# Kernel optimization log

Hardware: AMD Instinct MI355X
Metric: run time of the kernel (lower is better)

Reference implementation:

```python
"""One inference step of a hybrid streaming encoder trunk (DEPTH layers) for two request groups sharing one set of weights.

Per layer (pre-RMSNorm, plain residual adds):
  xn = RMSNorm(x)
  z  = xn @ w_in   (single combined projection; columns split among all mixers and the merge gates)
  branch A: gated linear attention (GLA, 4 heads, dk=DK, dv=DV, low-rank data-dependent decay, per-token causal)
  branch B: short gated convolution  B * conv3(C * h)  (depthwise width-3, causal)
  branch C: cross-attention (4 heads) into 256 memory tokens
  each branch -> own D_MODEL-wide projection, merged by per-channel sigmoid gates from xn, then one output projection
  x = x + w_out(merge);  x = x + SwiGLU(RMSNorm(x))
Final RMSNorm on the trunk output.

Inputs:
  x_prompt (BATCH, SEQ, D_MODEL), x_sample (DEC_BATCH, DEC_SEQ, D_MODEL)
  state_gla   (DEPTH, DEC_BATCH, GLA_HEADS, GLA_DK, GLA_DV)  carried GLA matrix state
  cache_conv  (DEPTH, DEC_BATCH, CONV_K-1, CONV_W)          last 2 conv input rows (C*h)
  cache_mem_k (DEPTH, DEC_BATCH, N_MEM, XA_HEADS, XA_DH)     memory keys
  cache_mem_v (DEPTH, DEC_BATCH, N_MEM, XA_HEADS, XA_DH)     memory values
  mem_prompt  (BATCH, N_MEM, D_MODEL)
Output tuple:
  (y_prompt (BATCH, SEQ, D_MODEL),
   y_sample (DEC_BATCH, DEC_SEQ, D_MODEL),
   state_gla_prompt   (DEPTH, BATCH, GLA_HEADS, GLA_DK, GLA_DV),
   cache_conv_prompt  (DEPTH, BATCH, CONV_K-1, CONV_W),
   cache_mem_k_prompt (DEPTH, BATCH, N_MEM, XA_HEADS, XA_DH),
   cache_mem_v_prompt (DEPTH, BATCH, N_MEM, XA_HEADS, XA_DH),
   state_gla_sample   (DEPTH, DEC_BATCH, GLA_HEADS, GLA_DK, GLA_DV),
   cache_conv_sample  (DEPTH, DEC_BATCH, CONV_K-1, CONV_W))
"""
import jax, jax.numpy as jnp
from jax import lax
import numpy as np

D_MODEL = 4096
BATCH = 2
SEQ = 8192
DEPTH = 1
DEC_BATCH = 32
DEC_SEQ = 64

CHUNK = 64
GLA_BLOCK = CHUNK // 4
GLA_HEADS = 4
GLA_K = D_MODEL // 4
GLA_V = D_MODEL // 2
GLA_DK = GLA_K // GLA_HEADS
GLA_DV = GLA_V // GLA_HEADS
GATE_RANK = 16
GATE_NORM = 16.0
CONV_W = D_MODEL // 4
CONV_K = 3
XA_HEADS = 4
XA_W = D_MODEL // 4
XA_DH = XA_W // XA_HEADS
N_MEM = 256
D_FF = ((8 * D_MODEL + 3 * 256 - 1) // (3 * 256)) * 256
N_BRANCH = 3
IN_COLS = 2 * GLA_K + 2 * GLA_V + GATE_RANK + 3 * CONV_W + XA_W + N_BRANCH * D_MODEL
EPS = 1e-6


def _rmsnorm(x, g):
    xf = x.astype(jnp.float32)
    y = xf * lax.rsqrt(jnp.mean(xf * xf, axis=-1, keepdims=True) + EPS)
    return (y * g.astype(jnp.float32)).astype(x.dtype)


def _gla(q, k, v, log_a, s0):
    """Exact GLA recurrence S_t = diag(a_t) S_{t-1} + k_t v_t^T, o_t = q_t^T S_t, in blocks of GLA_BLOCK.
    q,k,log_a: (B,T,H,DK); v: (B,T,H,DV); s0: (B,H,DK,DV). Returns o (B,T,H,DV), S_T (float32)."""
    B, T, H, _ = q.shape
    DV = v.shape[-1]
    pad = (-T) % GLA_BLOCK
    nb = (T + pad) // GLA_BLOCK

    def blk(a):
        a = jnp.pad(a.astype(jnp.float32), ((0, 0), (0, pad), (0, 0), (0, 0)))
        return jnp.moveaxis(a.reshape(B, nb, GLA_BLOCK, H, a.shape[-1]), 1, 0)

    qb, kb, vb, gb = blk(q), blk(k), blk(v), blk(log_a)
    b = jnp.cumsum(gb, axis=2)
    b_last = b[:, :, -1]
    q_in = qb * jnp.exp(b)
    k_in = kb * jnp.exp(-b)
    k_out = kb * jnp.exp(b_last[:, :, None] - b)
    mask = jnp.tril(jnp.ones((GLA_BLOCK, GLA_BLOCK), dtype=bool))
    scores = jnp.where(mask, jnp.einsum('nbthk,nbshk->nbhts', q_in, k_in), 0.0)
    o_intra = jnp.einsum('nbhts,nbshv->nbthv', scores, vb)

    def step(S, inp):
        qi, ko, vv, bl = inp
        o = jnp.einsum('bthk,bhkv->bthv', qi, S)
        S = jnp.exp(bl)[..., None] * S + jnp.einsum('bshk,bshv->bhkv', ko, vv)
        return S, o

    S, o_inter = lax.scan(step, s0.astype(jnp.float32), (q_in, k_out, vb, b_last))
    o = jnp.moveaxis(o_intra + o_inter, 0, 1).reshape(B, T + pad, H, DV)[:, :T]
    return o.astype(v.dtype), S


def _mem_kv(mem, g_mem, w_mem_kv):
    B, M, _ = mem.shape
    k, v = jnp.split(_rmsnorm(mem, g_mem) @ w_mem_kv, 2, axis=-1)
    return k.reshape(B, M, XA_HEADS, XA_DH), v.reshape(B, M, XA_HEADS, XA_DH)


def _layer(x, s0, buf, mem_k, mem_v, g_mix, w_in, w_a2, b_a, g_gla_out, w_gla_o, w_conv, w_conv_o,
           w_xa_o, b_merge, w_out, g_ffn, w_ffn_gate, w_ffn_up, w_ffn_down):
    B, T, _ = x.shape
    xn = _rmsnorm(x, g_mix)
    z = xn @ w_in
    sizes = (GLA_K, GLA_K, GLA_V, GATE_RANK, GLA_V, CONV_W, CONV_W, CONV_W, XA_W, D_MODEL, D_MODEL, D_MODEL)
    q, k, v, a_lr, r, cb, cc, ch, xq, m0, m1, m2 = jnp.split(z, list(np.cumsum(sizes)[:-1]), axis=-1)

    q = q.reshape(B, T, GLA_HEADS, GLA_DK) * (GLA_DK ** -0.5)
    k = k.reshape(B, T, GLA_HEADS, GLA_DK)
    v = v.reshape(B, T, GLA_HEADS, GLA_DV)
    log_a = (jax.nn.log_sigmoid((a_lr @ w_a2 + b_a).astype(jnp.float32)) / GATE_NORM).reshape(B, T, GLA_HEADS, GLA_DK)
    o, s_new = _gla(q, k, v, log_a, s0)
    o = _rmsnorm(o, g_gla_out).reshape(B, T, GLA_V) * jax.nn.silu(r)
    y_gla = o @ w_gla_o

    u = cc * ch
    full = jnp.concatenate([buf.astype(u.dtype), u], axis=1)
    conv = sum(full[:, j:j + T] * w_conv[j] for j in range(CONV_K))
    new_buf = full[:, -(CONV_K - 1):]
    y_conv = (cb * conv) @ w_conv_o

    xq = xq.reshape(B, T, XA_HEADS, XA_DH)
    s = jnp.einsum('bthd,bmhd->bhtm', xq, mem_k).astype(jnp.float32) * (XA_DH ** -0.5)
    p = jax.nn.softmax(s, axis=-1).astype(x.dtype)
    y_xa = jnp.einsum('bhtm,bmhd->bthd', p, mem_v).reshape(B, T, XA_W) @ w_xa_o

    mixed = (jax.nn.sigmoid(m0 + b_merge[0]) * y_gla + jax.nn.sigmoid(m1 + b_merge[1]) * y_conv
             + jax.nn.sigmoid(m2 + b_merge[2]) * y_xa)
    x = x + mixed @ w_out

    hn = _rmsnorm(x, g_ffn)
    x = x + (jax.nn.silu(hn @ w_ffn_gate) * (hn @ w_ffn_up)) @ w_ffn_down
    return x, s_new.astype(s0.dtype), new_buf.astype(buf.dtype)


def setup_inputs(seed: int = 0) -> dict:
    key = jax.random.key(seed)
    ks = jax.random.split(key, 32)
    f32 = jnp.float32
    nrm = lambda k, shape, s: jax.random.normal(k, shape, f32) * s
    gain = lambda k, shape: 1.0 + 0.02 * jax.random.normal(k, shape, f32)
    L = DEPTH
    return {
        "x_prompt": nrm(ks[0], (BATCH, SEQ, D_MODEL), 1.0),
        "x_sample": nrm(ks[1], (DEC_BATCH, DEC_SEQ, D_MODEL), 1.0),
        "state_gla": nrm(ks[2], (L, DEC_BATCH, GLA_HEADS, GLA_DK, GLA_DV), 1.0),
        "cache_conv": nrm(ks[3], (L, DEC_BATCH, CONV_K - 1, CONV_W), 1.0),
        "cache_mem_k": nrm(ks[4], (L, DEC_BATCH, N_MEM, XA_HEADS, XA_DH), 1.0),
        "cache_mem_v": nrm(ks[5], (L, DEC_BATCH, N_MEM, XA_HEADS, XA_DH), 1.0),
        "mem_prompt": nrm(ks[6], (BATCH, N_MEM, D_MODEL), 1.0),
        "g_mix": gain(ks[7], (L, D_MODEL)),
        "w_in": nrm(ks[8], (L, D_MODEL, IN_COLS), D_MODEL ** -0.5),
        "w_a2": nrm(ks[9], (L, GATE_RANK, GLA_K), GATE_RANK ** -0.5),
        "b_a": nrm(ks[10], (L, GLA_K), 0.1),
        "g_gla_out": gain(ks[11], (L, GLA_DV)),
        "w_gla_o": nrm(ks[12], (L, GLA_V, D_MODEL), GLA_V ** -0.5),
        "w_conv": nrm(ks[13], (L, CONV_K, CONV_W), CONV_K ** -0.5),
        "w_conv_o": nrm(ks[14], (L, CONV_W, D_MODEL), CONV_W ** -0.5),
        "w_xa_o": nrm(ks[15], (L, XA_W, D_MODEL), XA_W ** -0.5),
        "g_mem": gain(ks[16], (L, D_MODEL)),
        "w_mem_kv": nrm(ks[17], (L, D_MODEL, 2 * XA_W), D_MODEL ** -0.5),
        "b_merge": nrm(ks[18], (L, N_BRANCH, D_MODEL), 0.1),
        "w_out": nrm(ks[19], (L, D_MODEL, D_MODEL), D_MODEL ** -0.5),
        "g_ffn": gain(ks[20], (L, D_MODEL)),
        "w_ffn_gate": nrm(ks[21], (L, D_MODEL, D_FF), D_MODEL ** -0.5),
        "w_ffn_up": nrm(ks[22], (L, D_MODEL, D_FF), D_MODEL ** -0.5),
        "w_ffn_down": nrm(ks[23], (L, D_FF, D_MODEL), D_FF ** -0.5),
        "g_final": gain(ks[24], (D_MODEL,)),
    }


def reference(x_prompt, x_sample, state_gla, cache_conv, cache_mem_k, cache_mem_v, mem_prompt,
              g_mix, w_in, w_a2, b_a, g_gla_out, w_gla_o, w_conv, w_conv_o, w_xa_o, g_mem, w_mem_kv,
              b_merge, w_out, g_ffn, w_ffn_gate, w_ffn_up, w_ffn_down, g_final):
    bp = x_prompt.shape[0]
    hp, hs = x_prompt, x_sample
    gla_p, conv_p, mk_p, mv_p, gla_s, conv_s = [], [], [], [], [], []
    for l in range(DEPTH):
        lw = (g_mix[l], w_in[l], w_a2[l], b_a[l], g_gla_out[l], w_gla_o[l], w_conv[l], w_conv_o[l],
              w_xa_o[l], b_merge[l], w_out[l], g_ffn[l], w_ffn_gate[l], w_ffn_up[l], w_ffn_down[l])
        mk, mv = _mem_kv(mem_prompt, g_mem[l], w_mem_kv[l])
        s0 = jnp.zeros((bp, GLA_HEADS, GLA_DK, GLA_DV), state_gla.dtype)
        buf0 = jnp.zeros((bp, CONV_K - 1, CONV_W), cache_conv.dtype)
        hp, sp, bufp = _layer(hp, s0, buf0, mk, mv, *lw)
        hs, ss, bufs = _layer(hs, state_gla[l], cache_conv[l], cache_mem_k[l], cache_mem_v[l], *lw)
        gla_p.append(sp); conv_p.append(bufp); mk_p.append(mk); mv_p.append(mv)
        gla_s.append(ss); conv_s.append(bufs)
    y_prompt = _rmsnorm(hp, g_final)
    y_sample = _rmsnorm(hs, g_final)
    return (y_prompt, y_sample, jnp.stack(gla_p), jnp.stack(conv_p), jnp.stack(mk_p), jnp.stack(mv_p),
            jnp.stack(gla_s), jnp.stack(conv_s))
```

## Files before the change

### kernel.hip

```cpp
#include <hip/hip_runtime.h>
#include <cstdio>
#include <cstdint>

namespace pg8 {
#define PG8_LAS __attribute__((address_space(3)))
typedef unsigned short bf16_t;
typedef short bf16x8 __attribute__((ext_vector_type(8)));
typedef float f32x4 __attribute__((ext_vector_type(4)));
typedef unsigned u32x4 __attribute__((ext_vector_type(4)));
constexpr int BM = 256, BK = 64, HALF = 128, HTB = HALF * BK * 2  , STAGE_BYTES = 8 * HTB, NXCD = 8, WGM = 8;

__host__ __device__ __forceinline__ int lds_byte(int r, int c) { const int st = (r >> 4) * 2 + (c >> 5), rr = r & 15, cc = c & 31, ob = rr * 64 + cc * 2; return st * 1024 + (ob ^ (((ob >> 9) & 1) << 5)); }
__host__ __device__ __forceinline__ void stage_rc(int b, int& R, int& C) { const int st = b / 1024, sb = b % 1024, swz = sb ^ (((sb >> 9) & 1) << 5); R = (st >> 1) * 16 + swz / 64; C = (st & 1) * 32 + (swz % 64) / 2; }
__host__ __device__ __forceinline__ int perm32(int rho) { const int n = rho >> 4, i = rho & 15; return 8 * (i >> 2) + 4 * n + (i & 3); }

struct Unit { int pm, pn; };
struct Gemm { const bf16_t* A; const bf16_t* Bt; int M, N, K; };

struct StaticOrder {
    int nM, nN, nwg, G, c;
    __host__ __device__ void init(int M, int N, int G_, int c_) { nM = M / BM; nN = N / BM; nwg = nM * nN; G = G_; c = c_; }
    __host__ __device__ bool next(int i, Unit& u) const {
        const long L = (long)i * G + c; if (L >= nwg || c < 0) return false;
        int wgid = (int)L; { const int q = nwg / NXCD, r = nwg % NXCD, xcd = wgid % NXCD, off = wgid / NXCD; wgid = (xcd < r ? xcd * (q + 1) : r * (q + 1) + (xcd - r) * q) + off; }
        const int nig = WGM * nN, gid = wgid / nig, fm = gid * WGM, gsz = (nM - fm) < WGM ? (nM - fm) : WGM;
        u.pm = fm + ((wgid % nig) % gsz); u.pn = (wgid % nig) / gsz; return true;
    }
    __device__ __forceinline__ void a_ready(const Unit&) const {}
    __device__ __forceinline__ void done(const Unit&) const {}
};

typedef __bf16 bf16x2_t __attribute__((ext_vector_type(2)));
typedef float f32x2_t __attribute__((ext_vector_type(2)));
__device__ __forceinline__ unsigned cvt_pk_bf16(float lo, float hi) { const f32x2_t f = {lo, hi}; const bf16x2_t b = __builtin_convertvector(f, bf16x2_t); return __builtin_bit_cast(unsigned, b); }

template <class Epi, class Sched, bool ALIGN_EPI = false, bool SP2 = false>
__device__ __forceinline__ void gemm_phase(PG8_LAS unsigned char* lds, const Gemm g, const Sched& S, const Epi& E) {
    int tid_ = threadIdx.x; asm volatile("" : "+v"(tid_)); const int tid = tid_, wid = __builtin_amdgcn_readfirstlane(tid >> 6), lane = tid & 63, wr = wid >> 2, wc = wid & 3, fr = lane & 15, fq = lane >> 4;
    const int K = g.K, nt = K / BK;
    unsigned voffA[2], voffB[2];
#pragma unroll
    for (int i = 0; i < 2; ++i) { int R, C; stage_rc(tid * 16 + i * 8192, R, C); const int Rb = Epi::PERM ? ((R & ~31) + perm32(R & 31)) : R;
        voffA[i] = (unsigned)(R * K + C) * 2u; voffB[i] = (unsigned)(Rb * K + C) * 2u; }
    const size_t kstep = (size_t)(BK * 2);
    const size_t hstep = (size_t)HALF * K * 2;
    const size_t tstep = 2 * hstep;
    const unsigned ldsw = (unsigned)wid * 1024u;
    const int aoff = lds_byte(wr * 64 + fr, fq * 8), boff = lds_byte(wc * 32 + fr, fq * 8);
#define PG8_SA(b, h) (((b) * 2 + (h)) * HTB)
#define PG8_SB(b, h) ((4 + (b) * 2 + (h)) * HTB)
#define PG8_STAGE(bufoff, gbase, voff) do { _Pragma("unroll") for (int _i = 0; _i < 2; ++_i) \
        __builtin_amdgcn_global_load_lds((const unsigned*)((const char*)(gbase) + (voff)[_i]), (PG8_LAS unsigned*)(lds + (bufoff) + ldsw + _i * 8192), 16, 0, 0); } while (0)
#define PG8_LDA(dst, b, h) do { _Pragma("unroll") for (int m = 0; m < 4; ++m) _Pragma("unroll") for (int k = 0; k < 2; ++k) dst[m][k] = *(const PG8_LAS bf16x8*)(lds + PG8_SA(b, h) + aoff + m * 2048 + k * 1024); } while (0)
#define PG8_LDB(dst, b, h) do { _Pragma("unroll") for (int n = 0; n < 2; ++n) _Pragma("unroll") for (int k = 0; k < 2; ++k) dst[n][k] = *(const PG8_LAS bf16x8*)(lds + PG8_SB(b, h) + boff + n * 2048 + k * 1024); } while (0)
#define PG8_MMA(ai, bj, At, Bt) do { __builtin_amdgcn_s_setprio(1); _Pragma("unroll") for (int m = 0; m < 4; ++m) _Pragma("unroll") for (int n = 0; n < 2; ++n) _Pragma("unroll") for (int k = 0; k < 2; ++k) \
        acc[ai][bj][m][n] = __builtin_amdgcn_mfma_f32_16x16x32_bf16(Bt[n][k], At[m][k], acc[ai][bj][m][n], 0, 0, 0); __builtin_amdgcn_s_setprio(0); } while (0)
#define PG8_WAIT_V(n) asm volatile("s_waitcnt vmcnt(" #n ")" ::: "memory")
#define PG8_WAIT_L(n) asm volatile("s_waitcnt lgkmcnt(" #n ")" ::: "memory")
#define PG8_BAR __builtin_amdgcn_s_barrier()
#define PG8_SCHED __builtin_amdgcn_sched_barrier(0)
    Unit cur, nxt; int ui = 0;
    if (!S.next(0, cur)) return;
    f32x4 acc[2][2][4][2];
#pragma unroll
    for (int a = 0; a < 2; ++a)
#pragma unroll
        for (int b = 0; b < 2; ++b)
#pragma unroll
            for (int m = 0; m < 4; ++m)
#pragma unroll
                for (int n = 0; n < 2; ++n) acc[a][b][m][n] = (f32x4){0.f, 0.f, 0.f, 0.f};
    bf16x8 At[4][2], B0[2][2], B1[2][2];
    const char* cA = (const char*)g.A + (size_t)cur.pm * tstep; const char* cB = (const char*)g.Bt + (size_t)cur.pn * tstep;
    S.a_ready(cur);
    if constexpr (SP2) {
        PG8_STAGE(PG8_SB(0, 0), cB, voffB); PG8_STAGE(PG8_SB(0, 1), cB + hstep, voffB); PG8_STAGE(PG8_SA(0, 0), cA, voffA); PG8_STAGE(PG8_SA(0, 1), cA + hstep, voffA);
        if (wr == 1) PG8_BAR;
        PG8_WAIT_V(2); PG8_BAR;
        PG8_STAGE(PG8_SB(1, 0), cB + kstep, voffB); PG8_STAGE(PG8_SA(1, 0), cA + kstep, voffA); PG8_STAGE(PG8_SB(1, 1), cB + hstep + kstep, voffB);
        PG8_WAIT_V(6); PG8_BAR;
    } else {
        PG8_STAGE(PG8_SB(0, 0), cB, voffB); PG8_STAGE(PG8_SA(0, 0), cA, voffA); PG8_STAGE(PG8_SB(0, 1), cB + hstep, voffB); PG8_STAGE(PG8_SA(0, 1), cA + hstep, voffA);
        if (wr == 1) PG8_BAR;
        PG8_WAIT_V(4); PG8_BAR;
        PG8_STAGE(PG8_SB(1, 0), cB + kstep, voffB); PG8_STAGE(PG8_SA(1, 0), cA + kstep, voffA); PG8_STAGE(PG8_SB(1, 1), cB + hstep + kstep, voffB);
        PG8_WAIT_V(6); PG8_BAR;
    }
    for (;;) {
        const bool has_next = S.next(ui + 1, nxt);
        const char* nA = has_next ? (const char*)g.A + (size_t)nxt.pm * tstep : cA; const char* nB = has_next ? (const char*)g.Bt + (size_t)nxt.pn * tstep : cB;
        for (int t = 0; t < nt; t += 2) {
            const bool last = (t == nt - 2);
            const char* a1 = cA + (size_t)(t + 1) * kstep;
            const char* a2 = last ? nA : cA + (size_t)(t + 2) * kstep; const char* b2 = last ? nB : cB + (size_t)(t + 2) * kstep;
            const char* a3 = a2 + kstep; const char* b3 = b2 + kstep;
            if (last && has_next) S.a_ready(nxt);
            if constexpr (Epi::KHOOK) { if (t == 32 || t == 48) E.khook(acc, cur, t == 32 ? 0 : 1, wr, wc, fr, fq); }
            if constexpr (SP2) {
            PG8_LDB(B0, 0, 0); PG8_LDB(B1, 0, 1); PG8_SCHED; PG8_LDA(At, 0, 0); PG8_STAGE(PG8_SA(1, 1), a1 + hstep, voffA);
            PG8_WAIT_V(8); PG8_WAIT_L(0); PG8_BAR; PG8_MMA(0, 0, At, B0); PG8_MMA(0, 1, At, B1); PG8_BAR; PG8_SCHED;
            PG8_LDA(At, 0, 1); PG8_STAGE(PG8_SB(0, 0), b2, voffB); PG8_STAGE(PG8_SB(0, 1), b2 + hstep, voffB); PG8_STAGE(PG8_SA(0, 0), a2, voffA);
            PG8_WAIT_V(8); PG8_WAIT_L(0); PG8_BAR; PG8_MMA(1, 0, At, B0); PG8_MMA(1, 1, At, B1); PG8_BAR; PG8_SCHED;
            PG8_LDB(B0, 1, 0); PG8_LDB(B1, 1, 1); PG8_SCHED; PG8_LDA(At, 1, 0); PG8_STAGE(PG8_SA(0, 1), a2 + hstep, voffA);
            PG8_WAIT_V(8); PG8_WAIT_L(0); PG8_BAR; PG8_MMA(0, 0, At, B0); PG8_MMA(0, 1, At, B1); PG8_BAR; PG8_SCHED;
            PG8_LDA(At, 1, 1); PG8_STAGE(PG8_SB(1, 0), b3, voffB); PG8_STAGE(PG8_SB(1, 1), b3 + hstep, voffB); PG8_STAGE(PG8_SA(1, 0), a3, voffA);
            PG8_WAIT_V(8); PG8_WAIT_L(0); PG8_BAR; PG8_MMA(1, 0, At, B0); PG8_MMA(1, 1, At, B1); PG8_BAR; PG8_SCHED;
            } else {
            PG8_LDB(B0, 0, 0); PG8_SCHED; PG8_LDA(At, 0, 0); PG8_STAGE(PG8_SA(1, 1), a1 + hstep, voffA);
            PG8_WAIT_L(8); PG8_BAR; PG8_WAIT_L(0); PG8_MMA(0, 0, At, B0); PG8_BAR; PG8_SCHED;
            PG8_LDB(B1, 0, 1); PG8_STAGE(PG8_SB(0, 0), b2, voffB);
            PG8_BAR; PG8_WAIT_L(0); PG8_MMA(0, 1, At, B1); PG8_BAR;
            PG8_LDA(At, 0, 1); PG8_STAGE(PG8_SA(0, 0), a2, voffA);
            PG8_BAR; PG8_WAIT_L(0); PG8_MMA(1, 0, At, B0); PG8_BAR; PG8_SCHED;
            PG8_STAGE(PG8_SB(0, 1), b2 + hstep, voffB);
            PG8_WAIT_V(6); PG8_BAR; PG8_MMA(1, 1, At, B1); PG8_BAR;
            PG8_LDB(B0, 1, 0); PG8_SCHED; PG8_LDA(At, 1, 0); PG8_STAGE(PG8_SA(0, 1), a2 + hstep, voffA);
            PG8_WAIT_L(8); PG8_BAR; PG8_WAIT_L(0); PG8_MMA(0, 0, At, B0); PG8_BAR; PG8_SCHED;
            PG8_LDB(B1, 1, 1); PG8_STAGE(PG8_SB(1, 0), b3, voffB);
            PG8_BAR; PG8_WAIT_L(0); PG8_MMA(0, 1, At, B1); PG8_BAR;
            PG8_LDA(At, 1, 1); PG8_STAGE(PG8_SA(1, 0), a3, voffA);
            PG8_BAR; PG8_WAIT_L(0); PG8_MMA(1, 0, At, B0); PG8_BAR; PG8_SCHED;
            PG8_STAGE(PG8_SB(1, 1), b3 + hstep, voffB);
            PG8_WAIT_V(6); PG8_BAR; PG8_MMA(1, 1, At, B1); PG8_BAR;
            }
        }
        if constexpr (ALIGN_EPI) { if (wr == 0) PG8_BAR; }
        E(acc, cur, wr, wc, fr, fq); S.done(cur);
        if (!has_next) break;
#pragma unroll
        for (int a = 0; a < 2; ++a)
#pragma unroll
            for (int b = 0; b < 2; ++b)
#pragma unroll
                for (int m = 0; m < 4; ++m)
#pragma unroll
                    for (int n = 0; n < 2; ++n) acc[a][b][m][n] = (f32x4){0.f, 0.f, 0.f, 0.f};
        cur = nxt; cA = nA; cB = nB; ++ui;
        if constexpr (ALIGN_EPI) { if (wr == 1) PG8_BAR; }
    }
    PG8_WAIT_V(0);
    if constexpr (!ALIGN_EPI) { if (wr == 0) PG8_BAR; }
    PG8_BAR;
#undef PG8_SA
#undef PG8_SB
#undef PG8_STAGE
#undef PG8_LDA
#undef PG8_LDB
#undef PG8_MMA
#undef PG8_WAIT_V
#undef PG8_WAIT_L
#undef PG8_BAR
#undef PG8_SCHED
}
}

constexpr int NWAVES = 8, NTHR = NWAVES * 64;
constexpr int DM = 4096, TP = 2 * 8192, TS = 32 * 64, T = TP + TS;
constexpr int SEQP = 8192, NCHK = T / 64, NCHK_P = TP / 64;
constexpr int GK = 1024, GV = 2048, DK = 256, DV = 512, NH = 4, RANK = 16;
constexpr int CW = 1024, XW = 1024, XDH = 256, NMEM = 256, DFF = 11008;
constexpr int IN_COLS = 22544;
constexpr int ZS_LD = 10240, G_LD = 12288;
constexpr int ZQ = 0, ZK = 1024, ZV = 2048, ZR = 4096, ZCB = 6144, ZCC = 7168, ZCH = 8192, ZXQ = 9216;
constexpr int NIN_T = 22784;
constexpr int NGU_T = 22016;
constexpr float EPS = 1e-6f;
constexpr size_t O_Y = 0, O_SGP = 75497472, O_CCP = 76546048, O_MKP = 76550144, O_MVP = 77074432, O_SGS = 77598720, O_CCS = 94375936;
constexpr size_t MiB = 1u << 20;
constexpr size_t WS_CTL = 0, CTL_ZERO_BYTES = 1 * MiB;
constexpr size_t WS_RA = 1 * MiB;
constexpr size_t WS_DS0 = WS_RA, WS_DSS = WS_RA + 128 * MiB;
constexpr size_t WS_WBR = 180 * MiB, WS_WOUT = 212 * MiB, WS_WKV = 244 * MiB;
constexpr size_t WS_ZS = 260 * MiB;
constexpr size_t WS_MIX = WS_ZS, WS_HN = WS_ZS + 144 * MiB;
constexpr size_t WS_GATES = 620 * MiB;
constexpr size_t WS_DS1 = 1052 * MiB;
constexpr size_t WS_MKV = 1180 * MiB;
constexpr size_t WS_ALR = 1214 * MiB, WS_MEMN = 1216 * MiB, WS_AOUT = 1220 * MiB, WS_WDN = 1222 * MiB, WS_END = 1308 * MiB;
constexpr size_t OY_XN = 0, OY_BR = (size_t)T * DM * 2;

constexpr int CW_BAR = 4096;
constexpr int RING_BYTES = 131072, LDSCTL_OFF = RING_BYTES, MISC_OFF = LDSCTL_OFF + 320, LDS_BYTES = 147456;

#define GAS __attribute__((address_space(1)))
#define LAS __attribute__((address_space(3)))
typedef unsigned short bf16;
typedef unsigned v4u __attribute__((ext_vector_type(4)));
typedef unsigned v2u __attribute__((ext_vector_type(2)));
typedef float f32x4 __attribute__((ext_vector_type(4)));
#define LDS_WAIT() asm volatile("s_waitcnt lgkmcnt(0)" ::: "memory")
#define VM_WAIT() asm volatile("s_waitcnt vmcnt(0)" ::: "memory")
__device__ __forceinline__ float bf_lo(unsigned w) { return __uint_as_float(w << 16); }
__device__ __forceinline__ float bf_hi(unsigned w) { return __uint_as_float(w & 0xffff0000u); }
__device__ __forceinline__ float bf1(bf16 b) { return __uint_as_float(((unsigned)b) << 16); }
__device__ __forceinline__ unsigned pk2(float lo, float hi) { return pg8::cvt_pk_bf16(lo, hi); }
__device__ __forceinline__ bf16 f2bf1(float f) { return (bf16)(pg8::cvt_pk_bf16(f, 0.f) & 0xffffu); }
__device__ __forceinline__ void unpack8(const v4u w, float (&f)[8]) { f[0] = bf_lo(w.x); f[1] = bf_hi(w.x); f[2] = bf_lo(w.y); f[3] = bf_hi(w.y); f[4] = bf_lo(w.z); f[5] = bf_hi(w.z); f[6] = bf_lo(w.w); f[7] = bf_hi(w.w); }
__device__ __forceinline__ v4u pack8(const float (&f)[8]) { v4u w; w.x = pk2(f[0], f[1]); w.y = pk2(f[2], f[3]); w.z = pk2(f[4], f[5]); w.w = pk2(f[6], f[7]); return w; }
__device__ __forceinline__ float sigmoidf_(float x) { return __builtin_amdgcn_rcpf(1.f + __expf(-x)); }
__device__ __forceinline__ float wave_sum(float v) {
#pragma unroll
    for (int o = 1; o < 64; o <<= 1) v += __shfl_xor(v, o);
    return v;
}
__device__ __forceinline__ float wave_max(float v) {
#pragma unroll
    for (int o = 1; o < 64; o <<= 1) v = fmaxf(v, __shfl_xor(v, o));
    return v;
}

#define XB_TMO      128
#define XB_XCNT(j)  (256  + 64 * (j))
#define XB_XSUB(j)  (1280 + 64 * (j))
#define XB_XGEN(j)  (2304 + 64 * (j))
#define XB_TOP      3328
#define XB_TOPGEN   3392
#define XCD_BAR_WORDS 3456
#define XB_SPIN_CAP (1u << 22)
__device__ __forceinline__ unsigned xb_ld(unsigned* p)              { return __hip_atomic_load(p, __ATOMIC_RELAXED, __HIP_MEMORY_SCOPE_AGENT); }
__device__ __forceinline__ unsigned xb_add(unsigned* p, unsigned v) { return __hip_atomic_fetch_add(p, v, __ATOMIC_RELAXED, __HIP_MEMORY_SCOPE_AGENT); }
__device__ __forceinline__ unsigned xb_xcc_id() { return (unsigned)__builtin_amdgcn_s_getreg((3 << 11) | 20) & 0xFu; }
#define XB_SPIN(cond, bar) do { unsigned _sp = 0; while (cond) { __builtin_amdgcn_s_sleep(1); \
    if ((++_sp & 255u) == 0u) { if (xb_ld(&(bar)[XB_TMO])) break; if (_sp > XB_SPIN_CAP) { atomicAdd(&(bar)[XB_TMO], 1u); break; } } } } while (0)
struct XcdBarrier { unsigned* bar; unsigned x; volatile LAS unsigned* st; };
__device__ __forceinline__ XcdBarrier xcd_barrier_post(unsigned* bar, volatile LAS unsigned* st) {
    XcdBarrier b; b.bar = bar; b.x = xb_xcc_id(); b.st = st;
    if (threadIdx.x == 0) (void)xb_add(&bar[XB_XCNT(b.x)], 1u);
    return b;
}
__device__ __forceinline__ void xcd_barrier_complete(unsigned* bar, unsigned x, unsigned& nloc, unsigned& nx) {
    const unsigned G = gridDim.x * gridDim.y * gridDim.z;
    unsigned sum, cnt, mine, sp = 0u;
    for (;;) {
        sum = 0u; cnt = 0u; mine = 0u;
#pragma unroll
        for (unsigned j = 0; j < 16; ++j) { const unsigned c = xb_ld(&bar[XB_XCNT(j)]); sum += c; cnt += (c > 0u) ? 1u : 0u; mine = (j == x) ? c : mine; }
        if (sum == G) break;
        __builtin_amdgcn_s_sleep(1);
        if ((++sp & 255u) == 0u) { if (xb_ld(&bar[XB_TMO])) break; if (sp > XB_SPIN_CAP) { atomicAdd(&bar[XB_TMO], 1u); break; } }
    }
    nloc = mine > 0u ? mine : 1u; nx = cnt > 0u ? cnt : 1u;
}
__device__ __forceinline__ void xcd_barrier(const XcdBarrier& b) {
    asm volatile("s_waitcnt vmcnt(0)" ::: "memory");
    __syncthreads();
    if (threadIdx.x == 0) {
        unsigned* bar = b.bar;
        __builtin_amdgcn_s_waitcnt(0);
        unsigned nloc = b.st[0], nx = b.st[1];
        if (nloc == 0u) { xcd_barrier_complete(bar, b.x, nloc, nx); b.st[0] = nloc; b.st[1] = nx; }
        const unsigned old = xb_add(&bar[XB_XSUB(b.x)], 1u);
        const unsigned gen = old / nloc;
        if (old + 1u == (gen + 1u) * nloc) {
            __builtin_amdgcn_fence(__ATOMIC_RELEASE, "agent");
            asm volatile("s_waitcnt vmcnt(0)" ::: "memory");
            const unsigned og = xb_add(&bar[XB_TOP], 1u);
            const unsigned tg = og / nx;
            if (og + 1u == (tg + 1u) * nx) xb_add(&bar[XB_TOPGEN], 1u);
            else XB_SPIN(xb_ld(&bar[XB_TOPGEN]) == tg, bar);
            __builtin_amdgcn_fence(__ATOMIC_ACQUIRE, "agent");
            xb_add(&bar[XB_XGEN(b.x)], 1u);
            asm volatile("s_waitcnt vmcnt(0)" ::: "memory");
        } else {
            XB_SPIN(xb_ld(&bar[XB_XGEN(b.x)]) == gen, bar);
            __builtin_amdgcn_fence(__ATOMIC_ACQUIRE, "agent");
            asm volatile("s_waitcnt vmcnt(0)" ::: "memory");
        }
    }
    __syncthreads();
}

struct Frame {
    LAS unsigned char* lds;
    int wave, vcu, G;
    const float* in[25];
    float* out; unsigned char* ws;
};
enum InIdx { I_XP = 0, I_XS, I_SGLA, I_CCONV, I_CMK, I_CMV, I_MEMP, I_GMIX, I_WIN, I_WA2, I_BA, I_GGLA, I_WGLAO, I_WCONV, I_WCONVO, I_WXAO, I_GMEM, I_WMEMKV, I_BMERGE, I_WOUT, I_GFFN, I_WFG, I_WFU, I_WFD, I_GFINAL };

__device__ __forceinline__ const float* xrow_ptr(const Frame& F, int row) { return row < TP ? F.in[I_XP] + (size_t)row * DM : F.in[I_XS] + (size_t)(row - TP) * DM; }
__device__ __forceinline__ void chunk_seq(int ci, int& seq, int& cis) { if (ci < NCHK_P) { seq = ci >> 7; cis = ci & 127; } else { seq = 2 + (ci - NCHK_P); cis = 0; } }
__device__ __forceinline__ bf16* slot_ptr(const Frame& F, int ci, int h) {
    if (ci < 128) return (bf16*)(F.ws + WS_DS0) + ((size_t)(ci * NH + h) << 17);
    if (ci < 256) return (bf16*)(F.ws + WS_DS1) + ((size_t)((ci - 128) * NH + h) << 17);
    return (bf16*)(F.ws + WS_DSS) + ((size_t)((ci - 256) * NH + h) << 17);
}

__device__ __forceinline__ void tr_item(const float* Wp, size_t ldw, int nvalid, float scale, bf16* WTp, size_t ldt, LAS float* scr, int lane) {
    const int n = lane & 31;
#pragma unroll 8
    for (int i = 0; i < 32; ++i) { const int kk = 2 * i + (lane >> 5); scr[kk * 33 + n] = (n < nvalid) ? Wp[(size_t)kk * ldw + n] * scale : 0.f; }
    LDS_WAIT(); asm volatile("" ::: "memory");
    const int c = lane & 7;
#pragma unroll
    for (int j = 0; j < 4; ++j) { const int nn = (lane >> 3) + 8 * j; const LAS float* s = scr + (8 * c) * 33 + nn;
        v4u o; o.x = pk2(s[0 * 33], s[1 * 33]); o.y = pk2(s[2 * 33], s[3 * 33]); o.z = pk2(s[4 * 33], s[5 * 33]); o.w = pk2(s[6 * 33], s[7 * 33]);
        *(v4u*)(WTp + (size_t)nn * ldt + 8 * c) = o; }
    LDS_WAIT(); asm volatile("" ::: "memory");
}
__device__ __forceinline__ void rms_row_to_bf16(const float* xrow, const float* g, bf16* orow, int lane) {
    const f32x4* xr = (const f32x4*)xrow + lane; const f32x4* gr = (const f32x4*)g + lane;
    f32x4 v[16]; float s = 0.f;
#pragma unroll
    for (int j = 0; j < 16; ++j) { v[j] = xr[64 * j]; s += (v[j].x * v[j].x + v[j].y * v[j].y) + (v[j].z * v[j].z + v[j].w * v[j].w); }
    const float rstd = rsqrtf(wave_sum(s) * (1.f / DM) + EPS);
    v2u* o8 = (v2u*)orow + lane;
#pragma unroll
    for (int j = 0; j < 16; ++j) { const f32x4 gg = gr[64 * j]; v2u w; w.x = pk2(v[j].x * rstd * gg.x, v[j].y * rstd * gg.y); w.y = pk2(v[j].z * rstd * gg.z, v[j].w * rstd * gg.w); o8[64 * j] = w; }
}

namespace pg8 {
struct EpiZ {
    static constexpr bool PERM = true, KHOOK = false;
    bf16_t* zs; float* alr; bf16_t* gates; const float* bmerge;
    __device__ __forceinline__ void operator()(const f32x4 (&acc)[2][2][4][2], const Unit& u, int wr, int wc, int fr, int fq) const {
        const int row0 = u.pm * BM + wr * 64 + fr;
        if (u.pn < 40) {
            const int col0 = u.pn * BM + wc * 32 + 8 * fq;
#pragma unroll
            for (int ai = 0; ai < 2; ++ai)
#pragma unroll
                for (int m = 0; m < 4; ++m) { bf16_t* rowp = zs + (size_t)(row0 + ai * HALF + m * 16) * ZS_LD + col0;
#pragma unroll
                    for (int bj = 0; bj < 2; ++bj) { const f32x4 v0 = acc[ai][bj][m][0], v1 = acc[ai][bj][m][1];
                        u32x4 w; w.x = cvt_pk_bf16(v0[0], v0[1]); w.y = cvt_pk_bf16(v0[2], v0[3]); w.z = cvt_pk_bf16(v1[0], v1[1]); w.w = cvt_pk_bf16(v1[2], v1[3]);
                        *(u32x4*)(rowp + bj * HALF) = w; } }
        } else if (u.pn == 40) {
            if (wc == 0 && fq < 2) {
#pragma unroll
                for (int ai = 0; ai < 2; ++ai)
#pragma unroll
                    for (int m = 0; m < 4; ++m) { float* rp = alr + (size_t)(row0 + ai * HALF + m * 16) * RANK + 8 * fq;
                        *(f32x4*)rp = acc[ai][0][m][0]; *(f32x4*)(rp + 4) = acc[ai][0][m][1]; }
            }
        } else {
            const int col0 = (u.pn - 41) * BM + wc * 32 + 8 * fq;
            f32x4 bv[2][2];
#pragma unroll
            for (int bj = 0; bj < 2; ++bj)
#pragma unroll
                for (int n = 0; n < 2; ++n) bv[bj][n] = *(const f32x4*)(bmerge + col0 + bj * HALF + 4 * n);
#pragma unroll
            for (int ai = 0; ai < 2; ++ai)
#pragma unroll
                for (int m = 0; m < 4; ++m) { bf16_t* rowp = gates + (size_t)(row0 + ai * HALF + m * 16) * G_LD + col0;
#pragma unroll
                    for (int bj = 0; bj < 2; ++bj) { f32x4 v0 = acc[ai][bj][m][0] + bv[bj][0], v1 = acc[ai][bj][m][1] + bv[bj][1];
#pragma unroll
                        for (int j = 0; j < 4; ++j) { v0[j] = sigmoidf_(v0[j]); v1[j] = sigmoidf_(v1[j]); }
                        u32x4 w; w.x = cvt_pk_bf16(v0[0], v0[1]); w.y = cvt_pk_bf16(v0[2], v0[3]); w.z = cvt_pk_bf16(v1[0], v1[1]); w.w = cvt_pk_bf16(v1[2], v1[3]);
                        *(u32x4*)(rowp + bj * HALF) = w; } }
        }
    }
};
struct EpiKV {
    static constexpr bool PERM = true, KHOOK = false;
    float* outk; float* outv; bf16_t* mkv;
    __device__ __forceinline__ void operator()(const f32x4 (&acc)[2][2][4][2], const Unit& u, int wr, int wc, int fr, int fq) const {
        const int row0 = u.pm * BM + wr * 64 + fr, col0 = u.pn * BM + wc * 32 + 8 * fq;
        float* ob = col0 < 1024 ? outk + col0 : outv + (col0 - 1024);
#pragma unroll
        for (int ai = 0; ai < 2; ++ai)
#pragma unroll
            for (int m = 0; m < 4; ++m) { const int row = row0 + ai * HALF + m * 16;
#pragma unroll
                for (int bj = 0; bj < 2; ++bj) { const f32x4 v0 = acc[ai][bj][m][0], v1 = acc[ai][bj][m][1];
                    float* op = ob + (size_t)row * 1024 + bj * HALF; *(f32x4*)op = v0; *(f32x4*)(op + 4) = v1;
                    u32x4 w; w.x = cvt_pk_bf16(v0[0], v0[1]); w.y = cvt_pk_bf16(v0[2], v0[3]); w.z = cvt_pk_bf16(v1[0], v1[1]); w.w = cvt_pk_bf16(v1[2], v1[3]);
                    *(u32x4*)(mkv + (size_t)row * 2048 + col0 + bj * HALF) = w; } }
    }
};
struct EpiMix {
    static constexpr bool PERM = true, KHOOK = true;
    const bf16_t* gates; bf16_t* mixed;
    __device__ __forceinline__ void khook(f32x4 (&acc)[2][2][4][2], const Unit& u, int seg, int wr, int wc, int fr, int fq) const {
        const unsigned char* gb0 = (const unsigned char*)gates + ((size_t)(u.pm * BM + wr * 64) * G_LD + seg * DM + u.pn * BM + wc * 32) * 2;
        const unsigned lo = (unsigned)(fr * G_LD + 8 * fq) * 2u;
#pragma unroll
        for (int ai = 0; ai < 2; ++ai)
#pragma unroll
            for (int m = 0; m < 4; ++m) {
                u32x4 ga[2], gb[2];
#pragma unroll
                for (int bj = 0; bj < 2; ++bj) { const unsigned char* p = gb0 + (size_t)((ai * HALF + m * 16) * G_LD + bj * HALF) * 2; ga[bj] = *(const u32x4*)(p + lo); gb[bj] = *(const u32x4*)(p + DM * 2 + lo); }
#pragma unroll
                for (int bj = 0; bj < 2; ++bj) { float a[8], b[8]; unpack8(ga[bj], a); unpack8(gb[bj], b);
#pragma unroll
                    for (int j = 0; j < 4; ++j) { acc[ai][bj][m][0][j] *= a[j] * __builtin_amdgcn_rcpf(fmaxf(b[j], 1e-30f)); acc[ai][bj][m][1][j] *= a[4 + j] * __builtin_amdgcn_rcpf(fmaxf(b[4 + j], 1e-30f)); } }
                __builtin_amdgcn_sched_barrier(0);
            }
    }
    __device__ __forceinline__ void operator()(const f32x4 (&acc)[2][2][4][2], const Unit& u, int wr, int wc, int fr, int fq) const {
        const int row0 = u.pm * BM + wr * 64 + fr, col0 = u.pn * BM + wc * 32 + 8 * fq;
#pragma unroll
        for (int ai = 0; ai < 2; ++ai)
#pragma unroll
            for (int m = 0; m < 4; ++m) { const size_t row = (size_t)(row0 + ai * HALF + m * 16);
#pragma unroll
                for (int bj = 0; bj < 2; ++bj) { float g[8]; unpack8(*(const u32x4*)(gates + row * G_LD + 2 * DM + col0 + bj * HALF), g);
                    const f32x4 v0 = acc[ai][bj][m][0], v1 = acc[ai][bj][m][1];
                    u32x4 w; w.x = cvt_pk_bf16(v0[0] * g[0], v0[1] * g[1]); w.y = cvt_pk_bf16(v0[2] * g[2], v0[3] * g[3]); w.z = cvt_pk_bf16(v1[0] * g[4], v1[1] * g[5]); w.w = cvt_pk_bf16(v1[2] * g[6], v1[3] * g[7]);
                    *(u32x4*)(mixed + row * DM + col0 + bj * HALF) = w; } }
    }
};
struct EpiX1 {
    static constexpr bool PERM = false, KHOOK = false;
    const float* xp; const float* xs; float* out;
    __device__ __forceinline__ void operator()(const f32x4 (&acc)[2][2][4][2], const Unit& u, int wr, int wc, int fr, int fq) const {
        const int row0 = u.pm * BM + wr * 64 + fr, col0 = u.pn * BM + wc * 32 + 4 * fq;
#pragma unroll
        for (int ai = 0; ai < 2; ++ai)
#pragma unroll
            for (int m = 0; m < 4; ++m) { const int row = row0 + ai * HALF + m * 16; const float* xr = (row < TP ? xp + (size_t)row * DM : xs + (size_t)(row - TP) * DM) + col0; float* orow = out + (size_t)row * DM + col0;
#pragma unroll
                for (int bj = 0; bj < 2; ++bj)
#pragma unroll
                    for (int n = 0; n < 2; ++n) *(f32x4*)(orow + bj * HALF + n * 16) = *(const f32x4*)(xr + bj * HALF + n * 16) + acc[ai][bj][m][n]; }
    }
};
struct EpiGU {
    static constexpr bool PERM = true, KHOOK = false;
    bf16_t* h;
    __device__ __forceinline__ void operator()(const f32x4 (&acc)[2][2][4][2], const Unit& u, int wr, int wc, int fr, int fq) const {
        const int row0 = u.pm * BM + wr * 64 + fr, col0 = u.pn * HALF + wc * 32 + 8 * fq;
#pragma unroll
        for (int ai = 0; ai < 2; ++ai)
#pragma unroll
            for (int m = 0; m < 4; ++m) { float o[8];
#pragma unroll
                for (int n = 0; n < 2; ++n)
#pragma unroll
                    for (int j = 0; j < 4; ++j) { const float gt = acc[ai][0][m][n][j], up = acc[ai][1][m][n][j]; o[4 * n + j] = gt * sigmoidf_(gt) * up; }
                u32x4 w; w.x = cvt_pk_bf16(o[0], o[1]); w.y = cvt_pk_bf16(o[2], o[3]); w.z = cvt_pk_bf16(o[4], o[5]); w.w = cvt_pk_bf16(o[6], o[7]);
                *(u32x4*)(h + (size_t)(row0 + ai * HALF + m * 16) * DFF + col0) = w; }
    }
};
struct EpiDown {
    static constexpr bool PERM = false, KHOOK = false;
    float* out;
    __device__ __forceinline__ void operator()(const f32x4 (&acc)[2][2][4][2], const Unit& u, int wr, int wc, int fr, int fq) const {
        const int row0 = u.pm * BM + wr * 64 + fr, col0 = u.pn * BM + wc * 32 + 4 * fq;
#pragma unroll
        for (int ai = 0; ai < 2; ++ai)
#pragma unroll
            for (int m = 0; m < 4; ++m) { float* orow = out + (size_t)(row0 + ai * HALF + m * 16) * DM + col0;
#pragma unroll
                for (int bj = 0; bj < 2; ++bj)
#pragma unroll
                    for (int n = 0; n < 2; ++n) { f32x4* p = (f32x4*)(orow + bj * HALF + n * 16); *p = *p + acc[ai][bj][m][n]; } }
    }
};
struct KvOrder {
    int c;
    __device__ bool next(int i, Unit& u) const { if (i != 0 || c < 0 || c >= 16) return false; u.pm = c >> 3; u.pn = c & 7; return true; }
    __device__ __forceinline__ void a_ready(const Unit&) const {}
    __device__ __forceinline__ void done(const Unit&) const {}
};
}

__device__ __forceinline__ v4u ldg16(const unsigned char* ubase, unsigned off) { return *(const v4u*)(ubase + off); }
__device__ __forceinline__ void stg16(unsigned char* ubase, unsigned off, v4u v) { *(v4u*)(ubase + off) = v; }
__device__ __forceinline__ void win_map(int drow, int& src, int& nvalid, float& scale) {
    nvalid = 32; scale = 1.f;
    if (drow < 4096) { src = drow; if (drow < 1024) scale = 0.0625f; }
    else if (drow < 10240) { src = drow + 16; if (drow >= ZXQ) scale = 0.0625f; }
    else if (drow == 10240) { src = 4096; nvalid = 16; }
    else if (drow < 10496) { src = 0; nvalid = 0; }
    else src = drow - 240;
}
__device__ __forceinline__ void ph0_prologue(Frame& F) {
    int tid_ = threadIdx.x; asm volatile("" : "+v"(tid_)); const int tid = tid_, lane = tid & 63; (void)lane;
    LAS float* scr = (LAS float*)(F.lds + F.wave * 16384);
    const int gw = F.vcu * NWAVES + F.wave, NGW = F.G * NWAVES;
    bf16* Wint = (bf16*)(F.ws + WS_RA); bf16* Wbr = (bf16*)(F.ws + WS_WBR); bf16* Wout = (bf16*)(F.ws + WS_WOUT); bf16* Wkv = (bf16*)(F.ws + WS_WKV);
    constexpr int I_IN = (NIN_T / 32) * 64, I_GLA = 128 * 32, I_CV = 128 * 16, I_XA = 128 * 16, I_OUT = 128 * 64, I_KV = 64 * 64;
    constexpr int NITEMS = I_IN + I_GLA + I_CV + I_XA + I_OUT + I_KV;
    for (int it = gw; it < NITEMS; it += NGW) {
        int r = it;
        if (r < I_IN) { const int nb = r >> 6, kb = r & 63; int src, nv; float sc; win_map(nb * 32, src, nv, sc);
            tr_item(F.in[I_WIN] + (size_t)(kb * 64) * IN_COLS + src, IN_COLS, nv, sc, Wint + (size_t)(nb * 32) * DM + kb * 64, DM, scr, lane); continue; } r -= I_IN;
        if (r < I_GLA) { const int nb = r >> 5, kb = r & 31;
            tr_item(F.in[I_WGLAO] + (size_t)(kb * 64) * DM + nb * 32, DM, 32, 1.f, Wbr + (size_t)(nb * 32) * DM + kb * 64, DM, scr, lane); continue; } r -= I_GLA;
        if (r < I_CV) { const int nb = r >> 4, kb = r & 15;
            tr_item(F.in[I_WCONVO] + (size_t)(kb * 64) * DM + nb * 32, DM, 32, 1.f, Wbr + (size_t)(nb * 32) * DM + 2048 + kb * 64, DM, scr, lane); continue; } r -= I_CV;
        if (r < I_XA) { const int nb = r >> 4, kb = r & 15;
            tr_item(F.in[I_WXAO] + (size_t)(kb * 64) * DM + nb * 32, DM, 32, 1.f, Wbr + (size_t)(nb * 32) * DM + 3072 + kb * 64, DM, scr, lane); continue; } r -= I_XA;
        if (r < I_OUT) { const int nb = r >> 6, kb = r & 63;
            tr_item(F.in[I_WOUT] + (size_t)(kb * 64) * DM + nb * 32, DM, 32, 1.f, Wout + (size_t)(nb * 32) * DM + kb * 64, DM, scr, lane); continue; } r -= I_OUT;
        { const int nb = r >> 6, kb = r & 63;
            tr_item(F.in[I_WMEMKV] + (size_t)(kb * 64) * 2048 + nb * 32, 2048, 32, 1.f, Wkv + (size_t)(nb * 32) * DM + kb * 64, DM, scr, lane); }
    }
    bf16* xn = (bf16*)((unsigned char*)F.out + OY_XN); bf16* memn = (bf16*)(F.ws + WS_MEMN);
    for (int m = gw; m < T + 512; m += NGW) {
        if (m < T) rms_row_to_bf16(xrow_ptr(F, m), F.in[I_GMIX], xn + (size_t)m * DM, lane);
        else rms_row_to_bf16(F.in[I_MEMP] + (size_t)(m - T) * DM, F.in[I_GMEM], memn + (size_t)(m - T) * DM, lane);
    }
    bf16* mkv = (bf16*)(F.ws + WS_MKV);
    const int gt = F.vcu * NTHR + tid, NGT = F.G * NTHR;
    for (int i = gt; i < 2 * 32 * 256 * 256; i += NGT) {
        const int which = i >> 21, rem = i & ((1 << 21) - 1), row = rem >> 8, c4 = rem & 255;
        const f32x4 v = *((const f32x4*)(F.in[which ? I_CMV : I_CMK]) + (size_t)row * 256 + c4);
        v2u w; w.x = pk2(v.x, v.y); w.y = pk2(v.z, v.w);
        *(v2u*)(mkv + (size_t)(512 + row) * 2048 + which * 1024 + c4 * 4) = w;
    }
}

__device__ __forceinline__ void ph_g0(Frame& F) {
    int tid_ = threadIdx.x; asm volatile("" : "+v"(tid_)); const int tid = tid_, lane = tid & 63; (void)lane;
    bf16* zs = (bf16*)(F.ws + WS_ZS); const float* alr = (const float*)(F.ws + WS_ALR); float* Aout = (float*)(F.ws + WS_AOUT);
    LAS float* alr_s = (LAS float*)F.lds; LAS float* tot = alr_s + 64 * 16;
    const int c = tid & 127, tg = tid >> 7;
    for (int unit = F.vcu; unit < NCHK * 8; unit += F.G) {
        const int ci = unit >> 3, ch = (unit & 7) * 128 + c;
        __syncthreads();
        if (tid < 256) *(LAS f32x4*)(alr_s + tid * 4) = *(const f32x4*)(alr + (size_t)ci * 64 * RANK + tid * 4);
        float w[16];
#pragma unroll
        for (int r = 0; r < 16; ++r) w[r] = F.in[I_WA2][r * GK + ch];
        const float ba = F.in[I_BA][ch];
        __syncthreads();
        float Bl[16]; float run = 0.f;
#pragma unroll
        for (int tt = 0; tt < 16; ++tt) { const LAS float* ar = alr_s + (tg * 16 + tt) * 16; float x = ba;
#pragma unroll
            for (int r = 0; r < 16; ++r) x += ar[r] * w[r];
            const float ls = fminf(x, 0.f) - log1pf(__expf(-fabsf(x)));
            run += ls * 0.0625f; Bl[tt] = run; }
        tot[tg * 128 + c] = run;
        __syncthreads();
        float off = 0.f, blast = 0.f;
#pragma unroll
        for (int g = 0; g < 4; ++g) { const float tv = tot[g * 128 + c]; blast += tv; if (g < tg) off += tv; }
#pragma unroll
        for (int tt = 0; tt < 16; ++tt) { const float B = Bl[tt] + off; const size_t row = (size_t)ci * 64 + tg * 16 + tt;
            bf16* qp = zs + row * ZS_LD + ZQ + ch; bf16* kp = zs + row * ZS_LD + ZK + ch;
            *qp = f2bf1(bf1(*qp) * __expf(B)); *kp = f2bf1(bf1(*kp) * __expf(-B)); }
        if (tg == 0) Aout[(size_t)ci * GK + ch] = __expf(blast);
    }
}
__device__ __forceinline__ void ph_conv(Frame& F) {
    int tid_ = threadIdx.x; asm volatile("" : "+v"(tid_)); const int tid = tid_, lane = tid & 63; (void)lane;
    const bf16* zs = (const bf16*)(F.ws + WS_ZS); bf16* br = (bf16*)((unsigned char*)F.out + OY_BR);
    const int gt = F.vcu * NTHR + tid, NGT = F.G * NTHR;
    for (int item = gt; item < T * 128; item += NGT) {
        const int row = item >> 7, c8 = (item & 127) * 8;
        int t, Tlen, sb; if (row < TP) { t = row & (SEQP - 1); Tlen = SEQP; sb = -1; } else { t = (row - TP) & 63; Tlen = 64; sb = (row - TP) >> 6; }
        float u[3][8];
#pragma unroll
        for (int d = 0; d < 3; ++d) {
            if (t - d >= 0) { float a[8], b[8]; unpack8(*(const v4u*)(zs + (size_t)(row - d) * ZS_LD + ZCC + c8), a); unpack8(*(const v4u*)(zs + (size_t)(row - d) * ZS_LD + ZCH + c8), b);
#pragma unroll
                for (int j = 0; j < 8; ++j) u[d][j] = a[j] * b[j]; }
            else if (sb >= 0) { const float* bp = F.in[I_CCONV] + ((size_t)sb * 2 + (t - d + 2)) * CW + c8;
#pragma unroll
                for (int j = 0; j < 8; ++j) u[d][j] = bp[j]; }
            else {
#pragma unroll
                for (int j = 0; j < 8; ++j) u[d][j] = 0.f; }
        }
        float cb[8], o[8]; unpack8(*(const v4u*)(zs + (size_t)row * ZS_LD + ZCB + c8), cb);
        const float* wc = F.in[I_WCONV] + c8;
#pragma unroll
        for (int j = 0; j < 8; ++j) o[j] = cb[j] * (u[2][j] * wc[j] + u[1][j] * wc[CW + j] + u[0][j] * wc[2 * CW + j]);
        *(v4u*)(br + (size_t)row * DM + 2048 + c8) = pack8(o);
        if (t >= Tlen - 2) { float* ob = (sb < 0) ? F.out + O_CCP + ((size_t)(row >> 13) * 2 + (t - (Tlen - 2))) * CW + c8 : F.out + O_CCS + ((size_t)sb * 2 + (t - (Tlen - 2))) * CW + c8;
#pragma unroll
            for (int j = 0; j < 8; ++j) ob[j] = u[0][j]; }
    }
}
__device__ __forceinline__ void ph_g1(Frame& F) {
    int tid_ = threadIdx.x; asm volatile("" : "+v"(tid_)); const int tid = tid_;
    LAS unsigned char* kin_s = F.lds; LAS unsigned char* v_s = F.lds + 32768;
    const int i = tid >> 5, j = tid & 31, dk0 = 16 * i;
    const unsigned kld = (unsigned)((tid >> 5) * (ZS_LD * 2) + (tid & 31) * 16), klds = (unsigned)((tid >> 5) * 512 + (tid & 31) * 16);
    const unsigned vld = (unsigned)((tid >> 6) * (ZS_LD * 2) + (tid & 63) * 16), vlds = (unsigned)((tid >> 6) * 1024 + (tid & 63) * 16);
    for (int unit = F.vcu; unit < NCHK * NH; unit += F.G) {
        const int ci = unit >> 2, h = unit & 3;
        const unsigned char* zc = F.ws + WS_ZS + (size_t)ci * 64 * ZS_LD * 2;
        __syncthreads();
#pragma unroll
        for (int q = 0; q < 4; ++q) *(LAS v4u*)(kin_s + klds + q * 16 * 512) = ldg16(zc + (ZK + h * DK) * 2, kld + q * 16 * ZS_LD * 2);
#pragma unroll
        for (int q = 0; q < 8; ++q) *(LAS v4u*)(v_s + vlds + q * 8 * 1024) = ldg16(zc + (ZV + h * DV) * 2, vld + q * 8 * ZS_LD * 2);
        __syncthreads();
        unsigned char* slot = (unsigned char*)slot_ptr(F, ci, h);
        const float* Ap = (const float*)(F.ws + WS_AOUT) + (size_t)ci * GK + h * DK;
#pragma unroll 1
        for (int pass = 0; pass < 4; ++pass) {
            const int dv0 = (pass >> 1) * 256 + 8 * j, dkk = dk0 + 8 * (pass & 1);
            float acc[8][8];
#pragma unroll
            for (int a = 0; a < 8; ++a)
#pragma unroll
                for (int b = 0; b < 8; ++b) acc[a][b] = 0.f;
#pragma unroll 2
            for (int s = 0; s < 64; ++s) {
                float k0[8], vv[8];
                unpack8(*(const LAS v4u*)(kin_s + s * 512 + dkk * 2), k0); unpack8(*(const LAS v4u*)(v_s + s * 1024 + dv0 * 2), vv);
#pragma unroll
                for (int a = 0; a < 8; ++a)
#pragma unroll
                    for (int b = 0; b < 8; ++b) acc[a][b] += k0[a] * vv[b];
            }
            const unsigned so = (unsigned)(dkk * DV + dv0) * 2u;
#pragma unroll
            for (int a = 0; a < 8; ++a) { const float A = Ap[dkk + a]; float o[8];
#pragma unroll
                for (int b = 0; b < 8; ++b) o[b] = acc[a][b] * A;
                stg16(slot, so + a * (DV * 2), pack8(o)); }
        }
    }
}
__device__ __forceinline__ void ph_xattn(Frame& F) {
    int tid_ = threadIdx.x; asm volatile("" : "+v"(tid_)); const int tid = tid_, lane = tid & 63;
    constexpr int XS = 528, MS = 272;
    LAS unsigned char* xq_s = F.lds; LAS unsigned char* mk_s = F.lds + 64 * XS; LAS float* P_s = (LAS float*)mk_s;
    const int i = F.wave, j = lane;
    const unsigned qld = (unsigned)((tid >> 5) * (ZS_LD * 2) + (tid & 31) * 16), qlds = (unsigned)((tid >> 5) * XS + (tid & 31) * 16);
    const unsigned mld = (unsigned)((tid >> 4) * 4096 + (tid & 15) * 16), mlds = (unsigned)((tid >> 4) * MS + (tid & 15) * 16);
    for (int unit = F.vcu; unit < NCHK * NH; unit += F.G) {
        const int ci = unit >> 2, h = unit & 3; int seq, cis; chunk_seq(ci, seq, cis);
        const unsigned char* zc = F.ws + WS_ZS + (size_t)ci * 64 * ZS_LD * 2 + (ZXQ + h * XDH) * 2;
        const unsigned char* kb = F.ws + WS_MKV + ((size_t)seq * 256 * 2048 + h * XDH) * 2; const unsigned char* vb = kb + 2048;
        __syncthreads();
#pragma unroll
        for (int q = 0; q < 4; ++q) *(LAS v4u*)(xq_s + qlds + q * 16 * XS) = ldg16(zc, qld + q * 16 * ZS_LD * 2);
        float sc[8][4];
#pragma unroll
        for (int a = 0; a < 8; ++a)
#pragma unroll
            for (int b = 0; b < 4; ++b) sc[a][b] = 0.f;
#pragma unroll 1
        for (int half = 0; half < 2; ++half) {
            __syncthreads();
#pragma unroll
            for (int q = 0; q < 8; ++q) *(LAS v4u*)(mk_s + mlds + q * 32 * MS) = ldg16(kb + half * 256, mld + q * 32 * 4096);
            __syncthreads();
#pragma unroll 1
            for (int d8 = 0; d8 < 16; ++d8) {
                float kk[4][8];
#pragma unroll
                for (int b = 0; b < 4; ++b) unpack8(*(const LAS v4u*)(mk_s + (4 * j + b) * MS + d8 * 16), kk[b]);
#pragma unroll
                for (int a = 0; a < 8; ++a) { float qq[8]; unpack8(*(const LAS v4u*)(xq_s + (8 * i + a) * XS + half * 256 + d8 * 16), qq);
#pragma unroll
                    for (int b = 0; b < 4; ++b)
#pragma unroll
                        for (int e = 0; e < 8; ++e) sc[a][b] += qq[e] * kk[b][e]; }
            }
        }
#pragma unroll
        for (int a = 0; a < 8; ++a) {
            float mx = fmaxf(fmaxf(sc[a][0], sc[a][1]), fmaxf(sc[a][2], sc[a][3])); mx = wave_max(mx);
            float sm = 0.f;
#pragma unroll
            for (int b = 0; b < 4; ++b) { sc[a][b] = __expf(sc[a][b] - mx); sm += sc[a][b]; }
            sm = wave_sum(sm); const float inv = 1.f / sm;
#pragma unroll
            for (int b = 0; b < 4; ++b) sc[a][b] *= inv;
        }
        __syncthreads();
#pragma unroll
        for (int a = 0; a < 8; ++a) *(LAS f32x4*)(P_s + (8 * i + a) * 256 + 4 * j) = (f32x4){sc[a][0], sc[a][1], sc[a][2], sc[a][3]};
        __syncthreads();
        float o[8][4];
#pragma unroll
        for (int a = 0; a < 8; ++a)
#pragma unroll
            for (int b = 0; b < 4; ++b) o[a][b] = 0.f;
        const unsigned vo = (unsigned)j * 8u;
#pragma unroll 2
        for (int m4 = 0; m4 < 64; ++m4) {
            float vv[4][4];
#pragma unroll
            for (int e = 0; e < 4; ++e) { const v2u w = *(const v2u*)(vb + (size_t)(4 * m4 + e) * 4096 + vo); vv[e][0] = bf_lo(w.x); vv[e][1] = bf_hi(w.x); vv[e][2] = bf_lo(w.y); vv[e][3] = bf_hi(w.y); }
#pragma unroll
            for (int a = 0; a < 8; ++a) { const f32x4 p = *(const LAS f32x4*)(P_s + (8 * i + a) * 256 + 4 * m4);
#pragma unroll
                for (int e = 0; e < 4; ++e)
#pragma unroll
                    for (int b = 0; b < 4; ++b) o[a][b] += p[e] * vv[e][b]; }
        }
        unsigned char* bp = (unsigned char*)F.out + OY_BR + ((size_t)ci * 64 + 8 * i) * (DM * 2) + (3072 + h * XDH) * 2;
#pragma unroll
        for (int a = 0; a < 8; ++a) { v2u w; w.x = pk2(o[a][0], o[a][1]); w.y = pk2(o[a][2], o[a][3]);
            *(v2u*)(bp + (size_t)a * (DM * 2) + vo) = w; }
    }
}
__device__ __forceinline__ void ph_g2(Frame& F) {
    int tid_ = threadIdx.x; asm volatile("" : "+v"(tid_)); const int tid = tid_, lane = tid & 63; (void)lane;
    const float* Aout = (const float*)(F.ws + WS_AOUT);
    const int gt = F.vcu * NTHR + tid, NGT = F.G * NTHR;
    for (int item = gt; item < 2 * NH * DK * 64; item += NGT) {
        const int dv8 = item & 63, dk = (item >> 6) & 255, h = (item >> 14) & 3, seq = item >> 16;
        float S[8];
#pragma unroll
        for (int e = 0; e < 8; ++e) S[e] = 0.f;
        for (int c = 0; c < 128; ++c) { const int ci = seq * 128 + c;
            v4u* sp = (v4u*)(slot_ptr(F, ci, h) + (size_t)dk * DV + dv8 * 8); float d[8]; unpack8(*sp, d); *sp = pack8(S);
            const float a = Aout[(size_t)ci * GK + h * DK + dk];
#pragma unroll
            for (int e = 0; e < 8; ++e) S[e] = a * S[e] + d[e]; }
        float* op = F.out + O_SGP + ((size_t)((seq * NH + h) * DK + dk)) * DV + dv8 * 8;
        *(f32x4*)op = (f32x4){S[0], S[1], S[2], S[3]}; *(f32x4*)(op + 4) = (f32x4){S[4], S[5], S[6], S[7]};
    }
    for (int item = gt; item < 32 * NH * DK * 64; item += NGT) {
        const int dv8 = item & 63, dk = (item >> 6) & 255, h = (item >> 14) & 3, b = item >> 16; const int ci = NCHK_P + b;
        const size_t so = ((size_t)((b * NH + h) * DK + dk)) * DV + dv8 * 8;
        const f32x4 s0 = *(const f32x4*)(F.in[I_SGLA] + so), s1 = *(const f32x4*)(F.in[I_SGLA] + so + 4);
        float S[8] = {s0.x, s0.y, s0.z, s0.w, s1.x, s1.y, s1.z, s1.w};
        v4u* sp = (v4u*)(slot_ptr(F, ci, h) + (size_t)dk * DV + dv8 * 8); float d[8]; unpack8(*sp, d); *sp = pack8(S);
        const float a = Aout[(size_t)ci * GK + h * DK + dk];
#pragma unroll
        for (int e = 0; e < 8; ++e) S[e] = a * S[e] + d[e];
        float* op = F.out + O_SGS + so;
        *(f32x4*)op = (f32x4){S[0], S[1], S[2], S[3]}; *(f32x4*)(op + 4) = (f32x4){S[4], S[5], S[6], S[7]};
    }
}
__device__ __forceinline__ void ph_g3(Frame& F) {
    int tid_ = threadIdx.x; asm volatile("" : "+v"(tid_)); const int tid = tid_, lane = tid & 63;
    constexpr int QS = 528;
    LAS unsigned char* q_s = F.lds; LAS unsigned char* k_s = F.lds + 64 * QS; LAS float* P_s = (LAS float*)(F.lds + 2 * 64 * QS);
    const int i = F.wave, j = lane;
    const unsigned ldoff = (unsigned)((tid >> 5) * (ZS_LD * 2) + (tid & 31) * 16);
    const unsigned ldsoff = (unsigned)((tid >> 5) * QS + (tid & 31) * 16);
    for (int unit = F.vcu; unit < NCHK * NH; unit += F.G) {
        const int ci = unit >> 2, h = unit & 3;
        const unsigned char* zc = F.ws + WS_ZS + (size_t)ci * 64 * ZS_LD * 2;
        __syncthreads();
#pragma unroll
        for (int q = 0; q < 4; ++q) {
            *(LAS v4u*)(q_s + ldsoff + q * 16 * QS) = ldg16(zc + (ZQ + h * DK) * 2, ldoff + q * 16 * ZS_LD * 2);
            *(LAS v4u*)(k_s + ldsoff + q * 16 * QS) = ldg16(zc + (ZK + h * DK) * 2, ldoff + q * 16 * ZS_LD * 2); }
        __syncthreads();
        {
            const int t = tid >> 3, s0 = (tid & 7) * 8; float p[8];
#pragma unroll
            for (int e = 0; e < 8; ++e) p[e] = 0.f;
#pragma unroll 1
            for (int d8 = 0; d8 < 32; ++d8) { float qq[8]; unpack8(*(const LAS v4u*)(q_s + t * QS + d8 * 16), qq);
#pragma unroll
                for (int e = 0; e < 8; ++e) { float kk[8]; unpack8(*(const LAS v4u*)(k_s + (s0 + e) * QS + d8 * 16), kk);
#pragma unroll
                    for (int x = 0; x < 8; ++x) p[e] += qq[x] * kk[x]; }
                __builtin_amdgcn_sched_barrier(0); }
#pragma unroll
            for (int e = 0; e < 8; ++e) P_s[t * 65 + s0 + e] = (s0 + e <= t) ? p[e] : 0.f;
        }
        __syncthreads();
        const unsigned char* Sp = (const unsigned char*)slot_ptr(F, ci, h);
        const unsigned lo16 = (unsigned)j * 16u;
        float gg[8];
        { const f32x4 g0 = *(const f32x4*)(F.in[I_GGLA] + 8 * j), g1 = *(const f32x4*)(F.in[I_GGLA] + 8 * j + 4); gg[0] = g0.x; gg[1] = g0.y; gg[2] = g0.z; gg[3] = g0.w; gg[4] = g1.x; gg[5] = g1.y; gg[6] = g1.z; gg[7] = g1.w; }
#pragma unroll 1
        for (int ah = 0; ah < 2; ++ah) {
            const int t0 = 8 * i + 4 * ah;
            float acc[4][8];
#pragma unroll
            for (int a = 0; a < 4; ++a)
#pragma unroll
                for (int b = 0; b < 8; ++b) acc[a][b] = 0.f;
#pragma unroll 1
            for (int d8 = 0; d8 < 32; ++d8) {
                v4u qp[4];
#pragma unroll
                for (int a = 0; a < 4; ++a) qp[a] = *(const LAS v4u*)(q_s + (t0 + a) * QS + d8 * 16);
#pragma unroll
                for (int e2 = 0; e2 < 4; ++e2) { float s0[8], s1[8]; unpack8(ldg16(Sp + (size_t)(d8 * 8 + 2 * e2) * (DV * 2), lo16), s0); unpack8(ldg16(Sp + (size_t)(d8 * 8 + 2 * e2 + 1) * (DV * 2), lo16), s1);
#pragma unroll
                    for (int a = 0; a < 4; ++a) { const unsigned w = qp[a][e2]; const float q0 = bf_lo(w), q1 = bf_hi(w);
#pragma unroll
                        for (int b = 0; b < 8; ++b) acc[a][b] += q0 * s0[b] + q1 * s1[b]; } }
                __builtin_amdgcn_sched_barrier(0);
            }
            const unsigned char* vp = zc + (ZV + h * DV) * 2;
#pragma unroll 2
            for (int s = 0; s < t0 + 4; ++s) {
                float vv[8]; unpack8(ldg16(vp + (size_t)s * (ZS_LD * 2), lo16), vv);
#pragma unroll
                for (int a = 0; a < 4; ++a) { const float p = P_s[(t0 + a) * 65 + s];
#pragma unroll
                    for (int b = 0; b < 8; ++b) acc[a][b] += p * vv[b]; }
                __builtin_amdgcn_sched_barrier(0);
            }
            const unsigned char* rp = zc + (size_t)t0 * (ZS_LD * 2) + (ZR + h * DV) * 2;
            unsigned char* bp = (unsigned char*)F.out + OY_BR + ((size_t)ci * 64 + t0) * (DM * 2) + (h * DV) * 2;
#pragma unroll
            for (int a = 0; a < 4; ++a) { float ss = 0.f;
#pragma unroll
                for (int b = 0; b < 8; ++b) ss += acc[a][b] * acc[a][b];
                ss = wave_sum(ss); const float rstd = rsqrtf(ss * (1.f / DV) + EPS);
                float rr[8], o[8]; unpack8(ldg16(rp + (size_t)a * (ZS_LD * 2), lo16), rr);
#pragma unroll
                for (int b = 0; b < 8; ++b) o[b] = acc[a][b] * rstd * gg[b] * (rr[b] * sigmoidf_(rr[b]));
                *(v4u*)(bp + (size_t)a * (DM * 2) + lo16) = pack8(o); }
        }
    }
}
__device__ __forceinline__ void ph8_hn_ffnw(Frame& F) {
    int tid_ = threadIdx.x; asm volatile("" : "+v"(tid_)); const int tid = tid_, lane = tid & 63; (void)lane;
    LAS float* scr = (LAS float*)(F.lds + F.wave * 16384);
    const int gw = F.vcu * NWAVES + F.wave, NGW = F.G * NWAVES;
    bf16* Wgu = (bf16*)(F.ws + WS_RA); bf16* Wdn = (bf16*)(F.ws + WS_WDN); bf16* hn = (bf16*)(F.ws + WS_HN);
    constexpr int I_GU = (NGU_T / 32) * 64, I_DN = 128 * 172;
    for (int it = gw; it < I_GU + I_DN; it += NGW) {
        int r = it;
        if (r < I_GU) { const int nb = r >> 6, kb = r & 63, drow = nb * 32, tl = drow >> 8, w = drow & 255;
            const float* W = (w < 128) ? F.in[I_WFG] : F.in[I_WFU]; const int src = tl * 128 + (w & 127);
            tr_item(W + (size_t)(kb * 64) * DFF + src, DFF, 32, 1.f, Wgu + (size_t)drow * DM + kb * 64, DM, scr, lane); continue; } r -= I_GU;
        { const int nb = r / 172, kb = r % 172;
            tr_item(F.in[I_WFD] + (size_t)(kb * 64) * DM + nb * 32, DM, 32, 1.f, Wdn + (size_t)(nb * 32) * DFF + kb * 64, DFF, scr, lane); }
    }
    for (int m = gw; m < T; m += NGW) rms_row_to_bf16(F.out + (size_t)m * DM, F.in[I_GFFN], hn + (size_t)m * DM, lane);
}
__device__ __forceinline__ void ph11_final(Frame& F) {
    int tid_ = threadIdx.x; asm volatile("" : "+v"(tid_)); const int tid = tid_, lane = tid & 63; (void)lane;
    const int gw = F.vcu * NWAVES + F.wave, NGW = F.G * NWAVES;
    for (int m = gw; m < T; m += NGW) {
        f32x4* xr = (f32x4*)(F.out + (size_t)m * DM) + lane; const f32x4* gr = (const f32x4*)F.in[I_GFINAL] + lane;
        f32x4 v[16]; float s = 0.f;
#pragma unroll
        for (int j = 0; j < 16; ++j) { v[j] = xr[64 * j]; s += (v[j].x * v[j].x + v[j].y * v[j].y) + (v[j].z * v[j].z + v[j].w * v[j].w); }
        const float rstd = rsqrtf(wave_sum(s) * (1.f / DM) + EPS);
#pragma unroll
        for (int j = 0; j < 16; ++j) xr[64 * j] = v[j] * rstd * gr[64 * j];
    }
}

#ifndef MK_ONE_LAUNCH
#define MK_ONE_LAUNCH 1
#endif
constexpr int N_PHASES = 12;
struct Args { const float* in[25]; float* out; unsigned char* ws; int ph_lo, ph_hi; };
__global__ void __launch_bounds__(NTHR, 2) fwd_kernel(Args args) {
    extern __shared__ __attribute__((aligned(16))) unsigned char lds[];
    Frame F;
    F.lds = (LAS unsigned char*)lds;
    F.wave = __builtin_amdgcn_readfirstlane((int)threadIdx.x >> 6);
    F.G = gridDim.x; { const int bx = blockIdx.x; F.vcu = (F.G % 8 == 0) ? (bx % 8) * (F.G / 8) + bx / 8 : bx; }
#pragma unroll
    for (int i = 0; i < 25; ++i) F.in[i] = args.in[i];
    F.out = args.out; F.ws = args.ws;
    volatile LAS unsigned* MISC = (volatile LAS unsigned*)(F.lds + MISC_OFF);
    for (int u = threadIdx.x; u < (LDS_BYTES - LDSCTL_OFF) / 4; u += NTHR) ((LAS unsigned*)(F.lds + LDSCTL_OFF))[u] = 0u;
    __syncthreads();
    const int lo = args.ph_lo, hi = args.ph_hi;
    XcdBarrier bar; bar.bar = (unsigned*)(F.ws + WS_CTL) + CW_BAR; bar.x = 0; bar.st = nullptr;
    if (hi - lo > 1) bar = xcd_barrier_post((unsigned*)(F.ws + WS_CTL) + CW_BAR, MISC + 8);
#ifndef PH_MASK
#define PH_MASK 0xfff
#endif
#define IN(k) (((PH_MASK >> (k)) & 1) && lo <= (k) && (k) < hi)
#define SEAM(k) do { if (lo <= (k) && (k) + 1 < hi) xcd_barrier(bar); } while (0)

    if (IN(0)) { ph0_prologue(F); } SEAM(0);

    if (IN(1)) {
        { pg8::Gemm g{(const bf16*)(F.ws + WS_MEMN), (const bf16*)(F.ws + WS_WKV), 512, 2048, DM}; pg8::KvOrder S{(int)blockIdx.x - 8};
          pg8::EpiKV E{F.out + O_MKP, F.out + O_MVP, (bf16*)(F.ws + WS_MKV)};
          pg8::gemm_phase<pg8::EpiKV, pg8::KvOrder, true, true>(F.lds, g, S, E); }
        { pg8::Gemm g{(const bf16*)((unsigned char*)F.out + OY_XN), (const bf16*)(F.ws + WS_RA), T, NIN_T, DM}; pg8::StaticOrder S; S.init(T, NIN_T, F.G, (int)blockIdx.x);
          pg8::EpiZ E{(bf16*)(F.ws + WS_ZS), (float*)(F.ws + WS_ALR), (bf16*)(F.ws + WS_GATES), F.in[I_BMERGE]};
          pg8::gemm_phase<pg8::EpiZ, pg8::StaticOrder, true, true>(F.lds, g, S, E); }
    } SEAM(1);

    if (IN(2)) { ph_g0(F); ph_conv(F); } SEAM(2);
    if (IN(3)) { ph_g1(F); ph_xattn(F); } SEAM(3);
    if (IN(4)) { ph_g2(F); } SEAM(4);
    if (IN(5)) { ph_g3(F); } SEAM(5);

    if (IN(6)) {
        pg8::Gemm g{(const bf16*)((unsigned char*)F.out + OY_BR), (const bf16*)(F.ws + WS_WBR), T, DM, DM}; pg8::StaticOrder S; S.init(T, DM, F.G, (int)blockIdx.x);
        pg8::EpiMix E{(const bf16*)(F.ws + WS_GATES), (bf16*)(F.ws + WS_MIX)};
        pg8::gemm_phase<pg8::EpiMix, pg8::StaticOrder, true, true>(F.lds, g, S, E);
    } SEAM(6);

    if (IN(7)) {
        pg8::Gemm g{(const bf16*)(F.ws + WS_MIX), (const bf16*)(F.ws + WS_WOUT), T, DM, DM}; pg8::StaticOrder S; S.init(T, DM, F.G, (int)blockIdx.x);
        pg8::EpiX1 E{F.in[I_XP], F.in[I_XS], F.out};
        pg8::gemm_phase<pg8::EpiX1, pg8::StaticOrder, true, true>(F.lds, g, S, E);
    } SEAM(7);

    if (IN(8)) { ph8_hn_ffnw(F); } SEAM(8);

    if (IN(9)) {
        pg8::Gemm g{(const bf16*)(F.ws + WS_HN), (const bf16*)(F.ws + WS_RA), T, NGU_T, DM}; pg8::StaticOrder S; S.init(T, NGU_T, F.G, (int)blockIdx.x);
        pg8::EpiGU E{(bf16*)(F.ws + WS_GATES)};
        pg8::gemm_phase<pg8::EpiGU, pg8::StaticOrder, true, true>(F.lds, g, S, E);
    } SEAM(9);

    if (IN(10)) {
        pg8::Gemm g{(const bf16*)(F.ws + WS_GATES), (const bf16*)(F.ws + WS_WDN), T, DM, DFF}; pg8::StaticOrder S; S.init(T, DM, F.G, (int)blockIdx.x);
        pg8::EpiDown E{F.out};
        pg8::gemm_phase<pg8::EpiDown, pg8::StaticOrder, true, true>(F.lds, g, S, E);
    } SEAM(10);

    if (IN(11)) { ph11_final(F); }
#undef IN
#undef SEAM
}

extern "C" void kernel_launch(void* const* d_in, const int* in_sizes, int n_in, void* d_out, int out_size, void* d_ws, size_t ws_size, hipStream_t stream) {
    static int grid = 0;
    if (grid == 0) {
        if (n_in != 25 || in_sizes[0] != TP * DM || out_size != 94441472 || ws_size < WS_END) { fprintf(stderr, "kernel_launch: unexpected problem shape (n_in %d, out %d, ws %zu); nothing launched\n", n_in, out_size, ws_size); grid = -1; return; }
        int dev = 0, cus = 0, per_cu = 0;
        if (hipGetDevice(&dev) != hipSuccess || hipDeviceGetAttribute(&cus, hipDeviceAttributeMultiprocessorCount, dev) != hipSuccess) { grid = -1; return; }
        if (hipFuncSetAttribute((const void*)fwd_kernel, hipFuncAttributeMaxDynamicSharedMemorySize, LDS_BYTES) != hipSuccess) { fprintf(stderr, "kernel_launch: hipFuncSetAttribute failed\n"); grid = -1; return; }
        if (hipOccupancyMaxActiveBlocksPerMultiprocessor(&per_cu, (const void*)fwd_kernel, NTHR, LDS_BYTES) != hipSuccess || per_cu < 1) { fprintf(stderr, "kernel_launch: occupancy query says %d blocks per CU\n", per_cu); }
        (void)hipGetLastError();
        grid = cus;
    }
    if (grid < 0) return;
    if (hipMemsetAsync((char*)d_ws + WS_CTL, 0, CTL_ZERO_BYTES, stream) != hipSuccess) return;
    Args a{};
    for (int i = 0; i < 25; ++i) a.in[i] = (const float*)d_in[i];
    a.out = (float*)d_out; a.ws = (unsigned char*)d_ws;
#if MK_ONE_LAUNCH
    a.ph_lo = 0; a.ph_hi = N_PHASES;
    hipLaunchKernelGGL(fwd_kernel, dim3(grid), dim3(NTHR), LDS_BYTES, stream, a);
#else
    for (int p = 0; p < N_PHASES; ++p) { a.ph_lo = p; a.ph_hi = p + 1; hipLaunchKernelGGL(fwd_kernel, dim3(grid), dim3(NTHR), LDS_BYTES, stream, a); }
#endif
}
```

Measured before the change: 10.75 ms.

## Move GLA and cross-attention chunk math onto MFMA with transposed operand layouts

Adds a multi-problem GEMM scheduler so one phase also computes transposed V, transposed memory values and the memory K/V projection alongside the input projection. GLA state and intra-chunk work and cross-attention are rewritten to use bf16 MFMA fragments over transposed K/V buffers. This replaces the scalar FMA loops over LDS and global memory, which were a large share of the per-chunk cost. The price is extra workspace, redundant transposed writes and more complex epilogue branching.

Measured after the change: 10.13 ms. 5.8% less time.

```diff
diff --git a/kernel.hip b/kernel.hip
--- a/kernel.hip
+++ b/kernel.hip
@@ -14,37 +14,47 @@
 __host__ __device__ __forceinline__ void stage_rc(int b, int& R, int& C) { const int st = b / 1024, sb = b % 1024, swz = sb ^ (((sb >> 9) & 1) << 5); R = (st >> 1) * 16 + swz / 64; C = (st & 1) * 32 + (swz % 64) / 2; }
 __host__ __device__ __forceinline__ int perm32(int rho) { const int n = rho >> 4, i = rho & 15; return 8 * (i >> 2) + 4 * n + (i & 3); }
 
-struct Unit { int pm, pn; };
-struct Gemm { const bf16_t* A; const bf16_t* Bt; int M, N, K; };
-
-struct StaticOrder {
-    int nM, nN, nwg, G, c;
-    __host__ __device__ void init(int M, int N, int G_, int c_) { nM = M / BM; nN = N / BM; nwg = nM * nN; G = G_; c = c_; }
+struct Unit { int pm, pn, prob; const char* a; const char* b; };
+
+struct Prob { const char* A; const char* B; int nM, nN; };
+struct MultiOrder {
+    Prob p[4]; int np, G, c; size_t tstep;
+    __host__ __device__ void init(int K, int G_, int c_) { np = 0; G = G_; c = c_; tstep = (size_t)BM * K * 2; }
+    __host__ __device__ void add(const void* A, const void* B, int M, int N) { p[np].A = (const char*)A; p[np].B = (const char*)B; p[np].nM = M / BM; p[np].nN = N / BM; ++np; }
     __host__ __device__ bool next(int i, Unit& u) const {
-        const long L = (long)i * G + c; if (L >= nwg || c < 0) return false;
-        int wgid = (int)L; { const int q = nwg / NXCD, r = nwg % NXCD, xcd = wgid % NXCD, off = wgid / NXCD; wgid = (xcd < r ? xcd * (q + 1) : r * (q + 1) + (xcd - r) * q) + off; }
-        const int nig = WGM * nN, gid = wgid / nig, fm = gid * WGM, gsz = (nM - fm) < WGM ? (nM - fm) : WGM;
-        u.pm = fm + ((wgid % nig) % gsz); u.pn = (wgid % nig) / gsz; return true;
+        long L = (long)i * G + c; if (c < 0) return false;
+#pragma unroll
+        for (int q = 0; q < 4; ++q) { if (q >= np) break;
+            const int nM = p[q].nM, nN = p[q].nN, nwg = nM * nN;
+            if (L < nwg) {
+                int wgid = (int)L; { const int qq = nwg / NXCD, r = nwg % NXCD, xcd = wgid % NXCD, off = wgid / NXCD; wgid = (xcd < r ? xcd * (qq + 1) : r * (qq + 1) + (xcd - r) * qq) + off; }
+                const int nig = WGM * nN, gid = wgid / nig, fm = gid * WGM, gsz = (nM - fm) < WGM ? (nM - fm) : WGM;
+                u.pm = fm + ((wgid % nig) % gsz); u.pn = (wgid % nig) / gsz; u.prob = q;
+                u.a = p[q].A + (size_t)u.pm * tstep; u.b = p[q].B + (size_t)u.pn * tstep; return true; }
+            L -= nwg; }
+        return false;
     }
     __device__ __forceinline__ void a_ready(const Unit&) const {}
     __device__ __forceinline__ void done(const Unit&) const {}
 };
+struct StaticOrder : MultiOrder {
+    __host__ __device__ void init1(const void* A, const void* B, int M, int N, int K, int G_, int c_) { init(K, G_, c_); add(A, B, M, N); }
+};
 
 typedef __bf16 bf16x2_t __attribute__((ext_vector_type(2)));
 typedef float f32x2_t __attribute__((ext_vector_type(2)));
 __device__ __forceinline__ unsigned cvt_pk_bf16(float lo, float hi) { const f32x2_t f = {lo, hi}; const bf16x2_t b = __builtin_convertvector(f, bf16x2_t); return __builtin_bit_cast(unsigned, b); }
 
 template <class Epi, class Sched, bool ALIGN_EPI = false, bool SP2 = false>
-__device__ __forceinline__ void gemm_phase(PG8_LAS unsigned char* lds, const Gemm g, const Sched& S, const Epi& E) {
+__device__ __forceinline__ void gemm_phase(PG8_LAS unsigned char* lds, const int K, const Sched& S, const Epi& E) {
     int tid_ = threadIdx.x; asm volatile("" : "+v"(tid_)); const int tid = tid_, wid = __builtin_amdgcn_readfirstlane(tid >> 6), lane = tid & 63, wr = wid >> 2, wc = wid & 3, fr = lane & 15, fq = lane >> 4;
-    const int K = g.K, nt = K / BK;
+    const int nt = K / BK;
     unsigned voffA[2], voffB[2];
 #pragma unroll
     for (int i = 0; i < 2; ++i) { int R, C; stage_rc(tid * 16 + i * 8192, R, C); const int Rb = Epi::PERM ? ((R & ~31) + perm32(R & 31)) : R;
         voffA[i] = (unsigned)(R * K + C) * 2u; voffB[i] = (unsigned)(Rb * K + C) * 2u; }
     const size_t kstep = (size_t)(BK * 2);
     const size_t hstep = (size_t)HALF * K * 2;
-    const size_t tstep = 2 * hstep;
     const unsigned ldsw = (unsigned)wid * 1024u;
     const int aoff = lds_byte(wr * 64 + fr, fq * 8), boff = lds_byte(wc * 32 + fr, fq * 8);
 #define PG8_SA(b, h) (((b) * 2 + (h)) * HTB)
@@ -71,7 +81,7 @@
 #pragma unroll
                 for (int n = 0; n < 2; ++n) acc[a][b][m][n] = (f32x4){0.f, 0.f, 0.f, 0.f};
     bf16x8 At[4][2], B0[2][2], B1[2][2];
-    const char* cA = (const char*)g.A + (size_t)cur.pm * tstep; const char* cB = (const char*)g.Bt + (size_t)cur.pn * tstep;
+    const char* cA = cur.a; const char* cB = cur.b;
     S.a_ready(cur);
     if constexpr (SP2) {
         PG8_STAGE(PG8_SB(0, 0), cB, voffB); PG8_STAGE(PG8_SB(0, 1), cB + hstep, voffB); PG8_STAGE(PG8_SA(0, 0), cA, voffA); PG8_STAGE(PG8_SA(0, 1), cA + hstep, voffA);
@@ -88,7 +98,7 @@
     }
     for (;;) {
         const bool has_next = S.next(ui + 1, nxt);
-        const char* nA = has_next ? (const char*)g.A + (size_t)nxt.pm * tstep : cA; const char* nB = has_next ? (const char*)g.Bt + (size_t)nxt.pn * tstep : cB;
+        const char* nA = has_next ? nxt.a : cA; const char* nB = has_next ? nxt.b : cB;
         for (int t = 0; t < nt; t += 2) {
             const bool last = (t == nt - 2);
             const char* a1 = cA + (size_t)(t + 1) * kstep;
@@ -176,7 +186,11 @@
 constexpr size_t WS_GATES = 620 * MiB;
 constexpr size_t WS_DS1 = 1052 * MiB;
 constexpr size_t WS_MKV = 1180 * MiB;
-constexpr size_t WS_ALR = 1214 * MiB, WS_MEMN = 1216 * MiB, WS_AOUT = 1220 * MiB, WS_WDN = 1222 * MiB, WS_END = 1308 * MiB;
+constexpr size_t WS_ALR = 1214 * MiB, WS_MEMN = 1216 * MiB, WS_AOUT = 1220 * MiB, WS_WDN = 1222 * MiB;
+constexpr size_t WS_VT = 1308 * MiB;
+constexpr size_t WS_KINT = 1380 * MiB;
+constexpr size_t WS_MVT = 1416 * MiB;
+constexpr size_t WS_END = 1433 * MiB;
 constexpr size_t OY_XN = 0, OY_BR = (size_t)T * DM * 2;
 
 constexpr int CW_BAR = 4096;
@@ -312,10 +326,42 @@
 namespace pg8 {
 struct EpiZ {
     static constexpr bool PERM = true, KHOOK = false;
-    bf16_t* zs; float* alr; bf16_t* gates; const float* bmerge;
+    bf16_t* zs; float* alr; bf16_t* gates; const float* bmerge; bf16_t* vT; float* outk; float* outv; bf16_t* mkv; bf16_t* mvT;
     __device__ __forceinline__ void operator()(const f32x4 (&acc)[2][2][4][2], const Unit& u, int wr, int wc, int fr, int fq) const {
         const int row0 = u.pm * BM + wr * 64 + fr;
-        if (u.pn < 40) {
+        if (u.prob == 1) {
+            const int col0 = u.pn * BM + wc * 32 + 8 * fq;
+#pragma unroll
+            for (int ai = 0; ai < 2; ++ai)
+#pragma unroll
+                for (int m = 0; m < 4; ++m) { bf16_t* rowp = vT + (size_t)(row0 + ai * HALF + m * 16) * T + col0;
+#pragma unroll
+                    for (int bj = 0; bj < 2; ++bj) { const f32x4 v0 = acc[ai][bj][m][0], v1 = acc[ai][bj][m][1];
+                        u32x4 w; w.x = cvt_pk_bf16(v0[0], v0[1]); w.y = cvt_pk_bf16(v0[2], v0[3]); w.z = cvt_pk_bf16(v1[0], v1[1]); w.w = cvt_pk_bf16(v1[2], v1[3]);
+                        *(u32x4*)(rowp + bj * HALF) = w; } }
+        } else if (u.prob == 3) {
+            const int col0 = wc * 32 + 8 * fq; bf16_t* tb = mvT + (size_t)(u.pn * NH + u.pm) * 65536;
+#pragma unroll
+            for (int ai = 0; ai < 2; ++ai)
+#pragma unroll
+                for (int m = 0; m < 4; ++m) { bf16_t* rowp = tb + (size_t)(wr * 64 + fr + ai * HALF + m * 16) * 256 + col0;
+#pragma unroll
+                    for (int bj = 0; bj < 2; ++bj) { const f32x4 v0 = acc[ai][bj][m][0], v1 = acc[ai][bj][m][1];
+                        u32x4 w; w.x = cvt_pk_bf16(v0[0], v0[1]); w.y = cvt_pk_bf16(v0[2], v0[3]); w.z = cvt_pk_bf16(v1[0], v1[1]); w.w = cvt_pk_bf16(v1[2], v1[3]);
+                        *(u32x4*)(rowp + bj * HALF) = w; } }
+        } else if (u.prob == 2) {
+            const int col0 = u.pn * BM + wc * 32 + 8 * fq;
+            float* ob = col0 < 1024 ? outk + col0 : outv + (col0 - 1024);
+#pragma unroll
+            for (int ai = 0; ai < 2; ++ai)
+#pragma unroll
+                for (int m = 0; m < 4; ++m) { const int row = row0 + ai * HALF + m * 16;
+#pragma unroll
+                    for (int bj = 0; bj < 2; ++bj) { const f32x4 v0 = acc[ai][bj][m][0], v1 = acc[ai][bj][m][1];
+                        float* op = ob + (size_t)row * 1024 + bj * HALF; *(f32x4*)op = v0; *(f32x4*)(op + 4) = v1;
+                        u32x4 w; w.x = cvt_pk_bf16(v0[0], v0[1]); w.y = cvt_pk_bf16(v0[2], v0[3]); w.z = cvt_pk_bf16(v1[0], v1[1]); w.w = cvt_pk_bf16(v1[2], v1[3]);
+                        *(u32x4*)(mkv + (size_t)row * 2048 + col0 + bj * HALF) = w; } }
+        } else if (u.pn < 40) {
             const int col0 = u.pn * BM + wc * 32 + 8 * fq;
 #pragma unroll
             for (int ai = 0; ai < 2; ++ai)
@@ -351,23 +397,6 @@
                         u32x4 w; w.x = cvt_pk_bf16(v0[0], v0[1]); w.y = cvt_pk_bf16(v0[2], v0[3]); w.z = cvt_pk_bf16(v1[0], v1[1]); w.w = cvt_pk_bf16(v1[2], v1[3]);
                         *(u32x4*)(rowp + bj * HALF) = w; } }
         }
-    }
-};
-struct EpiKV {
-    static constexpr bool PERM = true, KHOOK = false;
-    float* outk; float* outv; bf16_t* mkv;
-    __device__ __forceinline__ void operator()(const f32x4 (&acc)[2][2][4][2], const Unit& u, int wr, int wc, int fr, int fq) const {
-        const int row0 = u.pm * BM + wr * 64 + fr, col0 = u.pn * BM + wc * 32 + 8 * fq;
-        float* ob = col0 < 1024 ? outk + col0 : outv + (col0 - 1024);
-#pragma unroll
-        for (int ai = 0; ai < 2; ++ai)
-#pragma unroll
-            for (int m = 0; m < 4; ++m) { const int row = row0 + ai * HALF + m * 16;
-#pragma unroll
-                for (int bj = 0; bj < 2; ++bj) { const f32x4 v0 = acc[ai][bj][m][0], v1 = acc[ai][bj][m][1];
-                    float* op = ob + (size_t)row * 1024 + bj * HALF; *(f32x4*)op = v0; *(f32x4*)(op + 4) = v1;
-                    u32x4 w; w.x = cvt_pk_bf16(v0[0], v0[1]); w.y = cvt_pk_bf16(v0[2], v0[3]); w.z = cvt_pk_bf16(v1[0], v1[1]); w.w = cvt_pk_bf16(v1[2], v1[3]);
-                    *(u32x4*)(mkv + (size_t)row * 2048 + col0 + bj * HALF) = w; } }
     }
 };
 struct EpiMix {
@@ -449,12 +478,6 @@
 #pragma unroll
                     for (int n = 0; n < 2; ++n) { f32x4* p = (f32x4*)(orow + bj * HALF + n * 16); *p = *p + acc[ai][bj][m][n]; } }
     }
-};
-struct KvOrder {
-    int c;
-    __device__ bool next(int i, Unit& u) const { if (i != 0 || c < 0 || c >= 16) return false; u.pm = c >> 3; u.pn = c & 7; return true; }
-    __device__ __forceinline__ void a_ready(const Unit&) const {}
-    __device__ __forceinline__ void done(const Unit&) const {}
 };
 }
 
@@ -497,17 +520,20 @@
     }
     bf16* mkv = (bf16*)(F.ws + WS_MKV);
     const int gt = F.vcu * NTHR + tid, NGT = F.G * NTHR;
-    for (int i = gt; i < 2 * 32 * 256 * 256; i += NGT) {
-        const int which = i >> 21, rem = i & ((1 << 21) - 1), row = rem >> 8, c4 = rem & 255;
-        const f32x4 v = *((const f32x4*)(F.in[which ? I_CMV : I_CMK]) + (size_t)row * 256 + c4);
+    for (int i = gt; i < 32 * 256 * 256; i += NGT) {
+        const int row = i >> 8, c4 = i & 255;
+        const f32x4 v = *((const f32x4*)(F.in[I_CMK]) + (size_t)row * 256 + c4);
         v2u w; w.x = pk2(v.x, v.y); w.y = pk2(v.z, v.w);
-        *(v2u*)(mkv + (size_t)(512 + row) * 2048 + which * 1024 + c4 * 4) = w;
-    }
+        *(v2u*)(mkv + (size_t)(512 + row) * 2048 + c4 * 4) = w;
+    }
+    bf16* mvT = (bf16*)(F.ws + WS_MVT);
+    for (int it = gw; it < 32 * 128; it += NGW) { const int b = it >> 7, nb = (it >> 2) & 31, kb = it & 3;
+        tr_item(F.in[I_CMV] + (size_t)b * 262144 + (size_t)(kb * 64) * 1024 + nb * 32, 1024, 32, 1.f, mvT + (size_t)(2 + b) * 262144 + (size_t)(nb * 32) * 256 + kb * 64, 256, scr, lane); }
 }
 
 __device__ __forceinline__ void ph_g0(Frame& F) {
     int tid_ = threadIdx.x; asm volatile("" : "+v"(tid_)); const int tid = tid_, lane = tid & 63; (void)lane;
-    bf16* zs = (bf16*)(F.ws + WS_ZS); const float* alr = (const float*)(F.ws + WS_ALR); float* Aout = (float*)(F.ws + WS_AOUT);
+    bf16* zs = (bf16*)(F.ws + WS_ZS); const float* alr = (const float*)(F.ws + WS_ALR); float* Aout = (float*)(F.ws + WS_AOUT); bf16* kinT = (bf16*)(F.ws + WS_KINT);
     LAS float* alr_s = (LAS float*)F.lds; LAS float* tot = alr_s + 64 * 16;
     const int c = tid & 127, tg = tid >> 7;
     for (int unit = F.vcu; unit < NCHK * 8; unit += F.G) {
@@ -531,10 +557,15 @@
         float off = 0.f, blast = 0.f;
 #pragma unroll
         for (int g = 0; g < 4; ++g) { const float tv = tot[g * 128 + c]; blast += tv; if (g < tg) off += tv; }
+        bf16 kt[16];
 #pragma unroll
         for (int tt = 0; tt < 16; ++tt) { const float B = Bl[tt] + off; const size_t row = (size_t)ci * 64 + tg * 16 + tt;
             bf16* qp = zs + row * ZS_LD + ZQ + ch; bf16* kp = zs + row * ZS_LD + ZK + ch;
-            *qp = f2bf1(bf1(*qp) * __expf(B)); *kp = f2bf1(bf1(*kp) * __expf(-B)); }
+            const bf16 kn = f2bf1(bf1(*kp) * __expf(-B)); kt[tt] = kn;
+            *qp = f2bf1(bf1(*qp) * __expf(B)); *kp = kn; }
+        { v4u w0, w1; w0.x = kt[0] | ((unsigned)kt[1] << 16); w0.y = kt[2] | ((unsigned)kt[3] << 16); w0.z = kt[4] | ((unsigned)kt[5] << 16); w0.w = kt[6] | ((unsigned)kt[7] << 16);
+          w1.x = kt[8] | ((unsigned)kt[9] << 16); w1.y = kt[10] | ((unsigned)kt[11] << 16); w1.z = kt[12] | ((unsigned)kt[13] << 16); w1.w = kt[14] | ((unsigned)kt[15] << 16);
+          bf16* ktp = kinT + (size_t)ch * T + ci * 64 + tg * 16; *(v4u*)ktp = w0; *(v4u*)(ktp + 8) = w1; }
         if (tg == 0) Aout[(size_t)ci * GK + ch] = __expf(blast);
     }
 }
@@ -568,233 +599,213 @@
             for (int j = 0; j < 8; ++j) ob[j] = u[0][j]; }
     }
 }
+typedef short bf16x8 __attribute__((ext_vector_type(8)));
+__device__ __forceinline__ bf16x8 ldfrag(const unsigned char* ubase, unsigned off) { return *(const bf16x8*)(ubase + off); }
 __device__ __forceinline__ void ph_g1(Frame& F) {
+    int tid_ = threadIdx.x; asm volatile("" : "+v"(tid_)); const int tid = tid_, lane = tid & 63, fr = lane & 15, fq = lane >> 4, w = F.wave;
+    const unsigned lrow = (unsigned)(fr * T + 8 * fq) * 2u;
+    for (int unit = F.vcu; unit < NCHK * NH; unit += F.G) {
+        const int ci = unit >> 2, h = unit & 3;
+        const unsigned char* vb = F.ws + WS_VT + ((size_t)(h * DV + 64 * w) * T + ci * 64) * 2;
+        const unsigned char* kb = F.ws + WS_KINT + ((size_t)(h * DK) * T + ci * 64) * 2;
+        unsigned char* slot = (unsigned char*)slot_ptr(F, ci, h);
+        const float* Ap = (const float*)(F.ws + WS_AOUT) + (size_t)ci * GK + h * DK;
+        bf16x8 fv[4][2];
+#pragma unroll
+        for (int n = 0; n < 4; ++n)
+#pragma unroll
+            for (int ks = 0; ks < 2; ++ks) fv[n][ks] = ldfrag(vb + (size_t)(16 * n) * T * 2 + ks * 64, lrow);
+#pragma unroll 1
+        for (int qd = 0; qd < 4; ++qd) {
+            bf16x8 fk[4][2]; f32x4 acc[4][4];
+#pragma unroll
+            for (int c = 0; c < 4; ++c)
+#pragma unroll
+                for (int ks = 0; ks < 2; ++ks) fk[c][ks] = ldfrag(kb + (size_t)(64 * qd + 16 * c) * T * 2 + ks * 64, lrow);
+#pragma unroll
+            for (int n = 0; n < 4; ++n)
+#pragma unroll
+                for (int c = 0; c < 4; ++c) { acc[n][c] = (f32x4){0.f, 0.f, 0.f, 0.f};
+#pragma unroll
+                    for (int ks = 0; ks < 2; ++ks) acc[n][c] = __builtin_amdgcn_mfma_f32_16x16x32_bf16(fk[c][ks], fv[n][ks], acc[n][c], 0, 0, 0); }
+#pragma unroll
+            for (int c = 0; c < 4; ++c) { const int dk0 = 64 * qd + 16 * c + 4 * fq; const f32x4 A = *(const f32x4*)(Ap + dk0);
+#pragma unroll
+                for (int n = 0; n < 4; ++n) { const f32x4 v = acc[n][c] * A; v2u o; o.x = pk2(v[0], v[1]); o.y = pk2(v[2], v[3]);
+                    *(v2u*)(slot + ((size_t)(64 * w + 16 * n + fr) * DK + dk0) * 2) = o; } }
+        }
+    }
+}
+__device__ __forceinline__ void ph_xattn(Frame& F) {
+    int tid_ = threadIdx.x; asm volatile("" : "+v"(tid_)); const int tid = tid_, lane = tid & 63, fr = lane & 15, fq = lane >> 4, w = F.wave;
+    const unsigned zrow = (unsigned)(fr * ZS_LD + 8 * fq) * 2u, krow = (unsigned)(fr * 2048 + 8 * fq) * 2u, vrow = (unsigned)(fr * 256 + 4 * fq) * 2u;
+    for (int pu = F.vcu; pu < NCHK * NH / 2; pu += F.G) {
+        const int unit = 2 * pu + (w >> 2), ci = unit >> 2, h = unit & 3; int seq, cis; chunk_seq(ci, seq, cis);
+        const int t0 = ci * 64 + 16 * (w & 3);
+        const unsigned char* qb = F.ws + WS_ZS + ((size_t)t0 * ZS_LD + ZXQ + h * XDH) * 2;
+        const unsigned char* kb = F.ws + WS_MKV + ((size_t)seq * 256 * 2048 + h * XDH) * 2;
+        const unsigned char* vb = F.ws + WS_MVT + (size_t)(seq * NH + h) * 65536 * 2;
+        bf16x8 fqx[8];
+#pragma unroll
+        for (int ks = 0; ks < 8; ++ks) fqx[ks] = ldfrag(qb + ks * 64, zrow);
+        f32x4 sc[16];
+#pragma unroll
+        for (int c = 0; c < 16; ++c) { sc[c] = (f32x4){0.f, 0.f, 0.f, 0.f};
+            bf16x8 fk[8];
+#pragma unroll
+            for (int ks = 0; ks < 8; ++ks) fk[ks] = ldfrag(kb + (size_t)(16 * c) * 4096 + ks * 64, krow);
+#pragma unroll
+            for (int ks = 0; ks < 8; ++ks) sc[c] = __builtin_amdgcn_mfma_f32_16x16x32_bf16(fk[ks], fqx[ks], sc[c], 0, 0, 0); }
+        float mx = -3.0e38f;
+#pragma unroll
+        for (int c = 0; c < 16; ++c) mx = fmaxf(mx, fmaxf(fmaxf(sc[c][0], sc[c][1]), fmaxf(sc[c][2], sc[c][3])));
+        mx = fmaxf(mx, __shfl_xor(mx, 16)); mx = fmaxf(mx, __shfl_xor(mx, 32));
+        float sm = 0.f;
+#pragma unroll
+        for (int c = 0; c < 16; ++c)
+#pragma unroll
+            for (int i = 0; i < 4; ++i) { const float e = __expf(sc[c][i] - mx); sc[c][i] = e; sm += e; }
+        sm += __shfl_xor(sm, 16); sm += __shfl_xor(sm, 32);
+        const float inv = 1.f / sm;
+        bf16x8 pb[8];
+#pragma unroll
+        for (int k2 = 0; k2 < 8; ++k2) { v4u u; u.x = pk2(sc[2 * k2][0] * inv, sc[2 * k2][1] * inv); u.y = pk2(sc[2 * k2][2] * inv, sc[2 * k2][3] * inv);
+            u.z = pk2(sc[2 * k2 + 1][0] * inv, sc[2 * k2 + 1][1] * inv); u.w = pk2(sc[2 * k2 + 1][2] * inv, sc[2 * k2 + 1][3] * inv); pb[k2] = __builtin_bit_cast(bf16x8, u); }
+        unsigned char* ob = (unsigned char*)F.out + OY_BR + ((size_t)(t0 + fr) * DM + 3072 + h * XDH + 4 * fq) * 2;
+#pragma unroll 4
+        for (int c = 0; c < 16; ++c) {
+            f32x4 oc = (f32x4){0.f, 0.f, 0.f, 0.f};
+            v2u va[8], vc[8];
+#pragma unroll
+            for (int k2 = 0; k2 < 8; ++k2) { const unsigned char* pp = vb + (size_t)(16 * c) * 512 + k2 * 64; va[k2] = *(const v2u*)(pp + vrow); vc[k2] = *(const v2u*)(pp + 32 + vrow); }
+#pragma unroll
+            for (int k2 = 0; k2 < 8; ++k2) { v4u u; u.x = va[k2].x; u.y = va[k2].y; u.z = vc[k2].x; u.w = vc[k2].y;
+                oc = __builtin_amdgcn_mfma_f32_16x16x32_bf16(__builtin_bit_cast(bf16x8, u), pb[k2], oc, 0, 0, 0); }
+            v2u ow; ow.x = pk2(oc[0], oc[1]); ow.y = pk2(oc[2], oc[3]); *(v2u*)(ob + c * 32) = ow;
+        }
+    }
+}
+__device__ __forceinline__ void ph_g2(Frame& F) {
     int tid_ = threadIdx.x; asm volatile("" : "+v"(tid_)); const int tid = tid_;
-    LAS unsigned char* kin_s = F.lds; LAS unsigned char* v_s = F.lds + 32768;
-    const int i = tid >> 5, j = tid & 31, dk0 = 16 * i;
-    const unsigned kld = (unsigned)((tid >> 5) * (ZS_LD * 2) + (tid & 31) * 16), klds = (unsigned)((tid >> 5) * 512 + (tid & 31) * 16);
-    const unsigned vld = (unsigned)((tid >> 6) * (ZS_LD * 2) + (tid & 63) * 16), vlds = (unsigned)((tid >> 6) * 1024 + (tid & 63) * 16);
+    const float* Aout = (const float*)(F.ws + WS_AOUT);
+    const int gt = F.vcu * NTHR + tid, NGT = F.G * NTHR;
+    for (int item = gt; item < 2 * NH * DV * 32; item += NGT) {
+        const int dk8 = item & 31, dv = (item >> 5) & 511, h = (item >> 14) & 3, seq = item >> 16;
+        float S[8];
+#pragma unroll
+        for (int e = 0; e < 8; ++e) S[e] = 0.f;
+#pragma unroll 4
+        for (int c = 0; c < 128; ++c) { const int ci = seq * 128 + c;
+            v4u* sp = (v4u*)(slot_ptr(F, ci, h) + (size_t)dv * DK + dk8 * 8); float d[8]; unpack8(*sp, d); *sp = pack8(S);
+            const float* ap = Aout + (size_t)ci * GK + h * DK + dk8 * 8; const f32x4 a0 = *(const f32x4*)ap, a1 = *(const f32x4*)(ap + 4);
+            S[0] = a0.x * S[0] + d[0]; S[1] = a0.y * S[1] + d[1]; S[2] = a0.z * S[2] + d[2]; S[3] = a0.w * S[3] + d[3];
+            S[4] = a1.x * S[4] + d[4]; S[5] = a1.y * S[5] + d[5]; S[6] = a1.z * S[6] + d[6]; S[7] = a1.w * S[7] + d[7]; }
+        float* op = F.out + O_SGP + ((size_t)((seq * NH + h) * DK + dk8 * 8)) * DV + dv;
+#pragma unroll
+        for (int e = 0; e < 8; ++e) op[(size_t)e * DV] = S[e];
+    }
+    LAS float* t_s = (LAS float*)F.lds;
+    for (int unit = F.vcu; unit < 32 * NH * 8; unit += F.G) {
+        const int vb = unit & 7, h = (unit >> 3) & 3, b = unit >> 5; const int ci = NCHK_P + b;
+        const size_t so = ((size_t)((b * NH + h) * DK)) * DV + vb * 64;
+        const float* s0p = F.in[I_SGLA] + so; float* outp = F.out + O_SGS + so;
+        bf16* slot = slot_ptr(F, ci, h) + (size_t)(vb * 64) * DK;
+        const float* ap = Aout + (size_t)ci * GK + h * DK;
+        __syncthreads();
+#pragma unroll
+        for (int q = 0; q < 8; ++q) { const int idx = tid + q * NTHR, dk = idx >> 4, d4 = (idx & 15) * 4;
+            const f32x4 v = *(const f32x4*)(s0p + (size_t)dk * DV + d4);
+            t_s[dk * 65 + d4] = v.x; t_s[dk * 65 + d4 + 1] = v.y; t_s[dk * 65 + d4 + 2] = v.z; t_s[dk * 65 + d4 + 3] = v.w; }
+        __syncthreads();
+#pragma unroll
+        for (int q = 0; q < 4; ++q) { const int idx = tid + q * NTHR, dv = idx >> 5, dk8 = idx & 31;
+            v4u* sp = (v4u*)(slot + (size_t)dv * DK + dk8 * 8); float d[8], s[8]; unpack8(*sp, d);
+#pragma unroll
+            for (int e = 0; e < 8; ++e) s[e] = t_s[(dk8 * 8 + e) * 65 + dv];
+            *sp = pack8(s);
+            const f32x4 a0 = *(const f32x4*)(ap + dk8 * 8), a1 = *(const f32x4*)(ap + dk8 * 8 + 4); const float a[8] = {a0.x, a0.y, a0.z, a0.w, a1.x, a1.y, a1.z, a1.w};
+#pragma unroll
+            for (int e = 0; e < 8; ++e) t_s[(dk8 * 8 + e) * 65 + dv] = a[e] * s[e] + d[e]; }
+        __syncthreads();
+#pragma unroll
+        for (int q = 0; q < 8; ++q) { const int idx = tid + q * NTHR, dk = idx >> 4, d4 = (idx & 15) * 4;
+            *(f32x4*)(outp + (size_t)dk * DV + d4) = (f32x4){t_s[dk * 65 + d4], t_s[dk * 65 + d4 + 1], t_s[dk * 65 + d4 + 2], t_s[dk * 65 + d4 + 3]}; }
+    }
+}
+__device__ __forceinline__ void ph_g3(Frame& F) {
+    int tid_ = threadIdx.x; asm volatile("" : "+v"(tid_)); const int tid = tid_, lane = tid & 63, fr = lane & 15, fq = lane >> 4, w = F.wave;
+    constexpr int PP = 144;
+    LAS unsigned char* P_s = F.lds; LAS float* red = (LAS float*)(F.lds + 64 * PP);
+    const unsigned zrow = (unsigned)(fr * ZS_LD + 8 * fq) * 2u;
+    const unsigned srow = (unsigned)(fr * DK + 8 * fq) * 2u;
+    const unsigned vrow = (unsigned)(fr * T + 8 * fq) * 2u;
     for (int unit = F.vcu; unit < NCHK * NH; unit += F.G) {
         const int ci = unit >> 2, h = unit & 3;
         const unsigned char* zc = F.ws + WS_ZS + (size_t)ci * 64 * ZS_LD * 2;
+        const unsigned char* qb = zc + (ZQ + h * DK) * 2; const unsigned char* kb = zc + (ZK + h * DK) * 2;
         __syncthreads();
-#pragma unroll
-        for (int q = 0; q < 4; ++q) *(LAS v4u*)(kin_s + klds + q * 16 * 512) = ldg16(zc + (ZK + h * DK) * 2, kld + q * 16 * ZS_LD * 2);
-#pragma unroll
-        for (int q = 0; q < 8; ++q) *(LAS v4u*)(v_s + vlds + q * 8 * 1024) = ldg16(zc + (ZV + h * DV) * 2, vld + q * 8 * ZS_LD * 2);
-        __syncthreads();
-        unsigned char* slot = (unsigned char*)slot_ptr(F, ci, h);
-        const float* Ap = (const float*)(F.ws + WS_AOUT) + (size_t)ci * GK + h * DK;
-#pragma unroll 1
-        for (int pass = 0; pass < 4; ++pass) {
-            const int dv0 = (pass >> 1) * 256 + 8 * j, dkk = dk0 + 8 * (pass & 1);
-            float acc[8][8];
-#pragma unroll
-            for (int a = 0; a < 8; ++a)
-#pragma unroll
-                for (int b = 0; b < 8; ++b) acc[a][b] = 0.f;
-#pragma unroll 2
-            for (int s = 0; s < 64; ++s) {
-                float k0[8], vv[8];
-                unpack8(*(const LAS v4u*)(kin_s + s * 512 + dkk * 2), k0); unpack8(*(const LAS v4u*)(v_s + s * 1024 + dv0 * 2), vv);
-#pragma unroll
-                for (int a = 0; a < 8; ++a)
-#pragma unroll
-                    for (int b = 0; b < 8; ++b) acc[a][b] += k0[a] * vv[b];
-            }
-            const unsigned so = (unsigned)(dkk * DV + dv0) * 2u;
-#pragma unroll
-            for (int a = 0; a < 8; ++a) { const float A = Ap[dkk + a]; float o[8];
-#pragma unroll
-                for (int b = 0; b < 8; ++b) o[b] = acc[a][b] * A;
-                stg16(slot, so + a * (DV * 2), pack8(o)); }
-        }
-    }
-}
-__device__ __forceinline__ void ph_xattn(Frame& F) {
-    int tid_ = threadIdx.x; asm volatile("" : "+v"(tid_)); const int tid = tid_, lane = tid & 63;
-    constexpr int XS = 528, MS = 272;
-    LAS unsigned char* xq_s = F.lds; LAS unsigned char* mk_s = F.lds + 64 * XS; LAS float* P_s = (LAS float*)mk_s;
-    const int i = F.wave, j = lane;
-    const unsigned qld = (unsigned)((tid >> 5) * (ZS_LD * 2) + (tid & 31) * 16), qlds = (unsigned)((tid >> 5) * XS + (tid & 31) * 16);
-    const unsigned mld = (unsigned)((tid >> 4) * 4096 + (tid & 15) * 16), mlds = (unsigned)((tid >> 4) * MS + (tid & 15) * 16);
-    for (int unit = F.vcu; unit < NCHK * NH; unit += F.G) {
-        const int ci = unit >> 2, h = unit & 3; int seq, cis; chunk_seq(ci, seq, cis);
-        const unsigned char* zc = F.ws + WS_ZS + (size_t)ci * 64 * ZS_LD * 2 + (ZXQ + h * XDH) * 2;
-        const unsigned char* kb = F.ws + WS_MKV + ((size_t)seq * 256 * 2048 + h * XDH) * 2; const unsigned char* vb = kb + 2048;
-        __syncthreads();
-#pragma unroll
-        for (int q = 0; q < 4; ++q) *(LAS v4u*)(xq_s + qlds + q * 16 * XS) = ldg16(zc, qld + q * 16 * ZS_LD * 2);
-        float sc[8][4];
-#pragma unroll
-        for (int a = 0; a < 8; ++a)
-#pragma unroll
-            for (int b = 0; b < 4; ++b) sc[a][b] = 0.f;
-#pragma unroll 1
-        for (int half = 0; half < 2; ++half) {
-            __syncthreads();
-#pragma unroll
-            for (int q = 0; q < 8; ++q) *(LAS v4u*)(mk_s + mlds + q * 32 * MS) = ldg16(kb + half * 256, mld + q * 32 * 4096);
-            __syncthreads();
-#pragma unroll 1
-            for (int d8 = 0; d8 < 16; ++d8) {
-                float kk[4][8];
-#pragma unroll
-                for (int b = 0; b < 4; ++b) unpack8(*(const LAS v4u*)(mk_s + (4 * j + b) * MS + d8 * 16), kk[b]);
-#pragma unroll
-                for (int a = 0; a < 8; ++a) { float qq[8]; unpack8(*(const LAS v4u*)(xq_s + (8 * i + a) * XS + half * 256 + d8 * 16), qq);
-#pragma unroll
-                    for (int b = 0; b < 4; ++b)
-#pragma unroll
-                        for (int e = 0; e < 8; ++e) sc[a][b] += qq[e] * kk[b][e]; }
-            }
-        }
-#pragma unroll
-        for (int a = 0; a < 8; ++a) {
-            float mx = fmaxf(fmaxf(sc[a][0], sc[a][1]), fmaxf(sc[a][2], sc[a][3])); mx = wave_max(mx);
-            float sm = 0.f;
-#pragma unroll
-            for (int b = 0; b < 4; ++b) { sc[a][b] = __expf(sc[a][b] - mx); sm += sc[a][b]; }
-            sm = wave_sum(sm); const float inv = 1.f / sm;
-#pragma unroll
-            for (int b = 0; b < 4; ++b) sc[a][b] *= inv;
+        {
+            const int a = w >> 1; f32x4 pc[2] = {(f32x4){0.f, 0.f, 0.f, 0.f}, (f32x4){0.f, 0.f, 0.f, 0.f}};
+#pragma unroll
+            for (int ks = 0; ks < 8; ++ks) { const bf16x8 fqn = ldfrag(qb + (size_t)(16 * a) * ZS_LD * 2 + ks * 64, zrow);
+#pragma unroll
+                for (int c2 = 0; c2 < 2; ++c2) { const bf16x8 fkn = ldfrag(kb + (size_t)(16 * (2 * (w & 1) + c2)) * ZS_LD * 2 + ks * 64, zrow);
+                    pc[c2] = __builtin_amdgcn_mfma_f32_16x16x32_bf16(fkn, fqn, pc[c2], 0, 0, 0); } }
+#pragma unroll
+            for (int c2 = 0; c2 < 2; ++c2) { const int t = 16 * a + fr, s0 = 16 * (2 * (w & 1) + c2) + 4 * fq; float pv[4];
+#pragma unroll
+                for (int i = 0; i < 4; ++i) pv[i] = (s0 + i <= t) ? pc[c2][i] : 0.f;
+                v2u o; o.x = pk2(pv[0], pv[1]); o.y = pk2(pv[2], pv[3]); *(LAS v2u*)(P_s + t * PP + s0 * 2) = o; }
         }
         __syncthreads();
-#pragma unroll
-        for (int a = 0; a < 8; ++a) *(LAS f32x4*)(P_s + (8 * i + a) * 256 + 4 * j) = (f32x4){sc[a][0], sc[a][1], sc[a][2], sc[a][3]};
+        f32x4 acc[4][4];
+#pragma unroll
+        for (int n = 0; n < 4; ++n)
+#pragma unroll
+            for (int a = 0; a < 4; ++a) acc[n][a] = (f32x4){0.f, 0.f, 0.f, 0.f};
+        const unsigned char* sb = (const unsigned char*)slot_ptr(F, ci, h) + (size_t)(64 * w) * DK * 2;
+#pragma unroll 2
+        for (int ks = 0; ks < 8; ++ks) {
+            bf16x8 fs[4], fqn[4];
+#pragma unroll
+            for (int n = 0; n < 4; ++n) fs[n] = ldfrag(sb + (size_t)(16 * n) * DK * 2 + ks * 64, srow);
+#pragma unroll
+            for (int a = 0; a < 4; ++a) fqn[a] = ldfrag(qb + (size_t)(16 * a) * ZS_LD * 2 + ks * 64, zrow);
+#pragma unroll
+            for (int n = 0; n < 4; ++n)
+#pragma unroll
+                for (int a = 0; a < 4; ++a) acc[n][a] = __builtin_amdgcn_mfma_f32_16x16x32_bf16(fs[n], fqn[a], acc[n][a], 0, 0, 0);
+        }
+        const unsigned char* vb = F.ws + WS_VT + ((size_t)(h * DV + 64 * w) * T + ci * 64) * 2;
+#pragma unroll
+        for (int ks = 0; ks < 2; ++ks) {
+            bf16x8 fv[4], fp[4];
+#pragma unroll
+            for (int n = 0; n < 4; ++n) fv[n] = ldfrag(vb + (size_t)(16 * n) * T * 2 + ks * 64, vrow);
+#pragma unroll
+            for (int a = 0; a < 4; ++a) fp[a] = *(const LAS bf16x8*)(P_s + (16 * a + fr) * PP + ks * 64 + fq * 16);
+#pragma unroll
+            for (int n = 0; n < 4; ++n)
+#pragma unroll
+                for (int a = 0; a < 4; ++a) acc[n][a] = __builtin_amdgcn_mfma_f32_16x16x32_bf16(fv[n], fp[a], acc[n][a], 0, 0, 0);
+        }
+#pragma unroll
+        for (int a = 0; a < 4; ++a) { float ss = 0.f;
+#pragma unroll
+            for (int n = 0; n < 4; ++n) ss += (acc[n][a][0] * acc[n][a][0] + acc[n][a][1] * acc[n][a][1]) + (acc[n][a][2] * acc[n][a][2] + acc[n][a][3] * acc[n][a][3]);
+            ss += __shfl_xor(ss, 16); ss += __shfl_xor(ss, 32);
+            if (fq == 0) red[(16 * a + fr) * 8 + w] = ss; }
         __syncthreads();
-        float o[8][4];
-#pragma unroll
-        for (int a = 0; a < 8; ++a)
-#pragma unroll
-            for (int b = 0; b < 4; ++b) o[a][b] = 0.f;
-        const unsigned vo = (unsigned)j * 8u;
-#pragma unroll 2
-        for (int m4 = 0; m4 < 64; ++m4) {
-            float vv[4][4];
-#pragma unroll
-            for (int e = 0; e < 4; ++e) { const v2u w = *(const v2u*)(vb + (size_t)(4 * m4 + e) * 4096 + vo); vv[e][0] = bf_lo(w.x); vv[e][1] = bf_hi(w.x); vv[e][2] = bf_lo(w.y); vv[e][3] = bf_hi(w.y); }
-#pragma unroll
-            for (int a = 0; a < 8; ++a) { const f32x4 p = *(const LAS f32x4*)(P_s + (8 * i + a) * 256 + 4 * m4);
-#pragma unroll
-                for (int e = 0; e < 4; ++e)
-#pragma unroll
-                    for (int b = 0; b < 4; ++b) o[a][b] += p[e] * vv[e][b]; }
-        }
-        unsigned char* bp = (unsigned char*)F.out + OY_BR + ((size_t)ci * 64 + 8 * i) * (DM * 2) + (3072 + h * XDH) * 2;
-#pragma unroll
-        for (int a = 0; a < 8; ++a) { v2u w; w.x = pk2(o[a][0], o[a][1]); w.y = pk2(o[a][2], o[a][3]);
-            *(v2u*)(bp + (size_t)a * (DM * 2) + vo) = w; }
-    }
-}
-__device__ __forceinline__ void ph_g2(Frame& F) {
-    int tid_ = threadIdx.x; asm volatile("" : "+v"(tid_)); const int tid = tid_, lane = tid & 63; (void)lane;
-    const float* Aout = (const float*)(F.ws + WS_AOUT);
-    const int gt = F.vcu * NTHR + tid, NGT = F.G * NTHR;
-    for (int item = gt; item < 2 * NH * DK * 64; item += NGT) {
-        const int dv8 = item & 63, dk = (item >> 6) & 255, h = (item >> 14) & 3, seq = item >> 16;
-        float S[8];
-#pragma unroll
-        for (int e = 0; e < 8; ++e) S[e] = 0.f;
-        for (int c = 0; c < 128; ++c) { const int ci = seq * 128 + c;
-            v4u* sp = (v4u*)(slot_ptr(F, ci, h) + (size_t)dk * DV + dv8 * 8); float d[8]; unpack8(*sp, d); *sp = pack8(S);
-            const float a = Aout[(size_t)ci * GK + h * DK + dk];
-#pragma unroll
-            for (int e = 0; e < 8; ++e) S[e] = a * S[e] + d[e]; }
-        float* op = F.out + O_SGP + ((size_t)((seq * NH + h) * DK + dk)) * DV + dv8 * 8;
-        *(f32x4*)op = (f32x4){S[0], S[1], S[2], S[3]}; *(f32x4*)(op + 4) = (f32x4){S[4], S[5], S[6], S[7]};
-    }
-    for (int item = gt; item < 32 * NH * DK * 64; item += NGT) {
-        const int dv8 = item & 63, dk = (item >> 6) & 255, h = (item >> 14) & 3, b = item >> 16; const int ci = NCHK_P + b;
-        const size_t so = ((size_t)((b * NH + h) * DK + dk)) * DV + dv8 * 8;
-        const f32x4 s0 = *(const f32x4*)(F.in[I_SGLA] + so), s1 = *(const f32x4*)(F.in[I_SGLA] + so + 4);
-        float S[8] = {s0.x, s0.y, s0.z, s0.w, s1.x, s1.y, s1.z, s1.w};
-        v4u* sp = (v4u*)(slot_ptr(F, ci, h) + (size_t)dk * DV + dv8 * 8); float d[8]; unpack8(*sp, d); *sp = pack8(S);
-        const float a = Aout[(size_t)ci * GK + h * DK + dk];
-#pragma unroll
-        for (int e = 0; e < 8; ++e) S[e] = a * S[e] + d[e];
-        float* op = F.out + O_SGS + so;
-        *(f32x4*)op = (f32x4){S[0], S[1], S[2], S[3]}; *(f32x4*)(op + 4) = (f32x4){S[4], S[5], S[6], S[7]};
-    }
-}
-__device__ __forceinline__ void ph_g3(Frame& F) {
-    int tid_ = threadIdx.x; asm volatile("" : "+v"(tid_)); const int tid = tid_, lane = tid & 63;
-    constexpr int QS = 528;
-    LAS unsigned char* q_s = F.lds; LAS unsigned char* k_s = F.lds + 64 * QS; LAS float* P_s = (LAS float*)(F.lds + 2 * 64 * QS);
-    const int i = F.wave, j = lane;
-    const unsigned ldoff = (unsigned)((tid >> 5) * (ZS_LD * 2) + (tid & 31) * 16);
-    const unsigned ldsoff = (unsigned)((tid >> 5) * QS + (tid & 31) * 16);
-    for (int unit = F.vcu; unit < NCHK * NH; unit += F.G) {
-        const int ci = unit >> 2, h = unit & 3;
-        const unsigned char* zc = F.ws + WS_ZS + (size_t)ci * 64 * ZS_LD * 2;
-        __syncthreads();
-#pragma unroll
-        for (int q = 0; q < 4; ++q) {
-            *(LAS v4u*)(q_s + ldsoff + q * 16 * QS) = ldg16(zc + (ZQ + h * DK) * 2, ldoff + q * 16 * ZS_LD * 2);
-            *(LAS v4u*)(k_s + ldsoff + q * 16 * QS) = ldg16(zc + (ZK + h * DK) * 2, ldoff + q * 16 * ZS_LD * 2); }
-        __syncthreads();
-        {
-            const int t = tid >> 3, s0 = (tid & 7) * 8; float p[8];
-#pragma unroll
-            for (int e = 0; e < 8; ++e) p[e] = 0.f;
-#pragma unroll 1
-            for (int d8 = 0; d8 < 32; ++d8) { float qq[8]; unpack8(*(const LAS v4u*)(q_s + t * QS + d8 * 16), qq);
-#pragma unroll
-                for (int e = 0; e < 8; ++e) { float kk[8]; unpack8(*(const LAS v4u*)(k_s + (s0 + e) * QS + d8 * 16), kk);
-#pragma unroll
-                    for (int x = 0; x < 8; ++x) p[e] += qq[x] * kk[x]; }
-                __builtin_amdgcn_sched_barrier(0); }
-#pragma unroll
-            for (int e = 0; e < 8; ++e) P_s[t * 65 + s0 + e] = (s0 + e <= t) ? p[e] : 0.f;
-        }
-        __syncthreads();
-        const unsigned char* Sp = (const unsigned char*)slot_ptr(F, ci, h);
-        const unsigned lo16 = (unsigned)j * 16u;
-        float gg[8];
-        { const f32x4 g0 = *(const f32x4*)(F.in[I_GGLA] + 8 * j), g1 = *(const f32x4*)(F.in[I_GGLA] + 8 * j + 4); gg[0] = g0.x; gg[1] = g0.y; gg[2] = g0.z; gg[3] = g0.w; gg[4] = g1.x; gg[5] = g1.y; gg[6] = g1.z; gg[7] = g1.w; }
-#pragma unroll 1
-        for (int ah = 0; ah < 2; ++ah) {
-            const int t0 = 8 * i + 4 * ah;
-            float acc[4][8];
-#pragma unroll
-            for (int a = 0; a < 4; ++a)
-#pragma unroll
-                for (int b = 0; b < 8; ++b) acc[a][b] = 0.f;
-#pragma unroll 1
-            for (int d8 = 0; d8 < 32; ++d8) {
-                v4u qp[4];
-#pragma unroll
-                for (int a = 0; a < 4; ++a) qp[a] = *(const LAS v4u*)(q_s + (t0 + a) * QS + d8 * 16);
-#pragma unroll
-                for (int e2 = 0; e2 < 4; ++e2) { float s0[8], s1[8]; unpack8(ldg16(Sp + (size_t)(d8 * 8 + 2 * e2) * (DV * 2), lo16), s0); unpack8(ldg16(Sp + (size_t)(d8 * 8 + 2 * e2 + 1) * (DV * 2), lo16), s1);
-#pragma unroll
-                    for (int a = 0; a < 4; ++a) { const unsigned w = qp[a][e2]; const float q0 = bf_lo(w), q1 = bf_hi(w);
-#pragma unroll
-                        for (int b = 0; b < 8; ++b) acc[a][b] += q0 * s0[b] + q1 * s1[b]; } }
-                __builtin_amdgcn_sched_barrier(0);
-            }
-            const unsigned char* vp = zc + (ZV + h * DV) * 2;
-#pragma unroll 2
-            for (int s = 0; s < t0 + 4; ++s) {
-                float vv[8]; unpack8(ldg16(vp + (size_t)s * (ZS_LD * 2), lo16), vv);
-#pragma unroll
-                for (int a = 0; a < 4; ++a) { const float p = P_s[(t0 + a) * 65 + s];
-#pragma unroll
-                    for (int b = 0; b < 8; ++b) acc[a][b] += p * vv[b]; }
-                __builtin_amdgcn_sched_barrier(0);
-            }
-            const unsigned char* rp = zc + (size_t)t0 * (ZS_LD * 2) + (ZR + h * DV) * 2;
-            unsigned char* bp = (unsigned char*)F.out + OY_BR + ((size_t)ci * 64 + t0) * (DM * 2) + (h * DV) * 2;
-#pragma unroll
-            for (int a = 0; a < 4; ++a) { float ss = 0.f;
-#pragma unroll
-                for (int b = 0; b < 8; ++b) ss += acc[a][b] * acc[a][b];
-                ss = wave_sum(ss); const float rstd = rsqrtf(ss * (1.f / DV) + EPS);
-                float rr[8], o[8]; unpack8(ldg16(rp + (size_t)a * (ZS_LD * 2), lo16), rr);
-#pragma unroll
-                for (int b = 0; b < 8; ++b) o[b] = acc[a][b] * rstd * gg[b] * (rr[b] * sigmoidf_(rr[b]));
-                *(v4u*)(bp + (size_t)a * (DM * 2) + lo16) = pack8(o); }
-        }
+        const unsigned char* rb = zc + (ZR + h * DV + 64 * w) * 2; unsigned char* bb = (unsigned char*)F.out + OY_BR + ((size_t)ci * 64 * DM + h * DV + 64 * w) * 2;
+#pragma unroll
+        for (int a = 0; a < 4; ++a) { const int t = 16 * a + fr; const LAS f32x4* rp = (const LAS f32x4*)(red + t * 8); const f32x4 r0 = rp[0], r1 = rp[1];
+            const float rstd = rsqrtf(((r0.x + r0.y) + (r0.z + r0.w) + (r1.x + r1.y) + (r1.z + r1.w)) * (1.f / DV) + EPS);
+#pragma unroll
+            for (int n = 0; n < 4; ++n) { const int dvl = 16 * n + 4 * fq; const f32x4 gg = *(const f32x4*)(F.in[I_GGLA] + 64 * w + dvl);
+                const v2u rw = *(const v2u*)(rb + (size_t)t * ZS_LD * 2 + dvl * 2); const float rr[4] = {bf_lo(rw.x), bf_hi(rw.x), bf_lo(rw.y), bf_hi(rw.y)}; float o[4];
+#pragma unroll
+                for (int i = 0; i < 4; ++i) o[i] = acc[n][a][i] * rstd * gg[i] * (rr[i] * sigmoidf_(rr[i]));
+                v2u ow; ow.x = pk2(o[0], o[1]); ow.y = pk2(o[2], o[3]); *(v2u*)(bb + (size_t)t * DM * 2 + dvl * 2) = ow; } }
     }
 }
 __device__ __forceinline__ void ph8_hn_ffnw(Frame& F) {
@@ -856,12 +867,11 @@
     if (IN(0)) { ph0_prologue(F); } SEAM(0);
 
     if (IN(1)) {
-        { pg8::Gemm g{(const bf16*)(F.ws + WS_MEMN), (const bf16*)(F.ws + WS_WKV), 512, 2048, DM}; pg8::KvOrder S{(int)blockIdx.x - 8};
-          pg8::EpiKV E{F.out + O_MKP, F.out + O_MVP, (bf16*)(F.ws + WS_MKV)};
-          pg8::gemm_phase<pg8::EpiKV, pg8::KvOrder, true, true>(F.lds, g, S, E); }
-        { pg8::Gemm g{(const bf16*)((unsigned char*)F.out + OY_XN), (const bf16*)(F.ws + WS_RA), T, NIN_T, DM}; pg8::StaticOrder S; S.init(T, NIN_T, F.G, (int)blockIdx.x);
-          pg8::EpiZ E{(bf16*)(F.ws + WS_ZS), (float*)(F.ws + WS_ALR), (bf16*)(F.ws + WS_GATES), F.in[I_BMERGE]};
-          pg8::gemm_phase<pg8::EpiZ, pg8::StaticOrder, true, true>(F.lds, g, S, E); }
+        pg8::MultiOrder S; S.init(DM, F.G, (int)blockIdx.x);
+        const bf16* xn = (const bf16*)((unsigned char*)F.out + OY_XN); const bf16* Wint = (const bf16*)(F.ws + WS_RA);
+        S.add(xn, Wint, T, NIN_T); S.add(Wint + (size_t)2048 * DM, xn, GV, T); S.add(F.ws + WS_MEMN, F.ws + WS_WKV, 512, 2048); S.add(F.ws + WS_WKV + (size_t)1024 * DM * 2, F.ws + WS_MEMN, 1024, 512);
+        pg8::EpiZ E{(bf16*)(F.ws + WS_ZS), (float*)(F.ws + WS_ALR), (bf16*)(F.ws + WS_GATES), F.in[I_BMERGE], (bf16*)(F.ws + WS_VT), F.out + O_MKP, F.out + O_MVP, (bf16*)(F.ws + WS_MKV), (bf16*)(F.ws + WS_MVT)};
+        pg8::gemm_phase<pg8::EpiZ, pg8::MultiOrder, true, true>(F.lds, DM, S, E);
     } SEAM(1);
 
     if (IN(2)) { ph_g0(F); ph_conv(F); } SEAM(2);
@@ -870,29 +880,29 @@
     if (IN(5)) { ph_g3(F); } SEAM(5);
 
     if (IN(6)) {
-        pg8::Gemm g{(const bf16*)((unsigned char*)F.out + OY_BR), (const bf16*)(F.ws + WS_WBR), T, DM, DM}; pg8::StaticOrder S; S.init(T, DM, F.G, (int)blockIdx.x);
+        pg8::StaticOrder S; S.init1((unsigned char*)F.out + OY_BR, F.ws + WS_WBR, T, DM, DM, F.G, (int)blockIdx.x);
         pg8::EpiMix E{(const bf16*)(F.ws + WS_GATES), (bf16*)(F.ws + WS_MIX)};
-        pg8::gemm_phase<pg8::EpiMix, pg8::StaticOrder, true, true>(F.lds, g, S, E);
+        pg8::gemm_phase<pg8::EpiMix, pg8::StaticOrder, true, true>(F.lds, DM, S, E);
     } SEAM(6);
 
     if (IN(7)) {
-        pg8::Gemm g{(const bf16*)(F.ws + WS_MIX), (const bf16*)(F.ws + WS_WOUT), T, DM, DM}; pg8::StaticOrder S; S.init(T, DM, F.G, (int)blockIdx.x);
+        pg8::StaticOrder S; S.init1(F.ws + WS_MIX, F.ws + WS_WOUT, T, DM, DM, F.G, (int)blockIdx.x);
         pg8::EpiX1 E{F.in[I_XP], F.in[I_XS], F.out};
-        pg8::gemm_phase<pg8::EpiX1, pg8::StaticOrder, true, true>(F.lds, g, S, E);
+        pg8::gemm_phase<pg8::EpiX1, pg8::StaticOrder, true, true>(F.lds, DM, S, E);
     } SEAM(7);
 
     if (IN(8)) { ph8_hn_ffnw(F); } SEAM(8);
 
     if (IN(9)) {
-        pg8::Gemm g{(const bf16*)(F.ws + WS_HN), (const bf16*)(F.ws + WS_RA), T, NGU_T, DM}; pg8::StaticOrder S; S.init(T, NGU_T, F.G, (int)blockIdx.x);
+        pg8::StaticOrder S; S.init1(F.ws + WS_HN, F.ws + WS_RA, T, NGU_T, DM, F.G, (int)blockIdx.x);
         pg8::EpiGU E{(bf16*)(F.ws + WS_GATES)};
-        pg8::gemm_phase<pg8::EpiGU, pg8::StaticOrder, true, true>(F.lds, g, S, E);
+        pg8::gemm_phase<pg8::EpiGU, pg8::StaticOrder, true, true>(F.lds, DM, S, E);
     } SEAM(9);
 
     if (IN(10)) {
-        pg8::Gemm g{(const bf16*)(F.ws + WS_GATES), (const bf16*)(F.ws + WS_WDN), T, DM, DFF}; pg8::StaticOrder S; S.init(T, DM, F.G, (int)blockIdx.x);
+        pg8::StaticOrder S; S.init1(F.ws + WS_GATES, F.ws + WS_WDN, T, DM, DFF, F.G, (int)blockIdx.x);
         pg8::EpiDown E{F.out};
-        pg8::gemm_phase<pg8::EpiDown, pg8::StaticOrder, true, true>(F.lds, g, S, E);
+        pg8::gemm_phase<pg8::EpiDown, pg8::StaticOrder, true, true>(F.lds, DFF, S, E);
     } SEAM(10);
 
     if (IN(11)) { ph11_final(F); }
```
